# Kernel tuning notes

Measured on AMD Instinct MI355X. Metric: run time of the kernel, lower is better.

The kernel has to match this reference:

```python
"""YOCO-style hybrid decoder trunk: gated DeltaNet layers, then differential-attention layers sharing one K/V.

Layers [0, DEPTH//2) use gated DeltaNet linear attention (chunked). Each has a combined q/k/v/z/beta/alpha
projection, a causal depthwise conv on q/k/v, L2-normalised q/k, per-head decay and a gated per-head RMSNorm.
The residual stream after the last DeltaNet layer (including its MLP) is projected once to a shared K/V.
Layers [DEPTH//2, DEPTH) use causal NoPE differential attention on that K/V, each with its own query
projection, lambda and sub-LN. Every layer ends with a squared-ReLU MLP. Each sub-layer is post-normalised:
x <- LayerNorm(alpha*x + f(x)).

Input x: (BATCH, SEQ, D_MODEL) float32. Output: (BATCH, SEQ, D_MODEL).
"""
import math
import jax, jax.numpy as jnp
from jax import lax

D_MODEL = 2048
BATCH = 8
SEQ = 4096
DEPTH = 4

N_A_LAYERS = DEPTH // 2
N_B_LAYERS = DEPTH - N_A_LAYERS
GDN_HEADS = 16
GDN_DK = 128
GDN_DV = 128
GDN_QK_WIDTH = GDN_HEADS * GDN_DK
GDN_V_WIDTH = GDN_HEADS * GDN_DV
GDN_CONV_CH = 2 * GDN_QK_WIDTH + GDN_V_WIDTH
GDN_PROJ = GDN_CONV_CH + GDN_V_WIDTH + 2 * GDN_HEADS
CONV_WIDTH = 4
CHUNK = 64
GDN_EPS = 1e-6
DIFF_HEADS = 16
DIFF_DK = D_MODEL // DIFF_HEADS // 2
DIFF_DV = 2 * DIFF_DK
DIFF_Q_WIDTH = 2 * DIFF_HEADS * DIFF_DK
DIFF_V_WIDTH = DIFF_HEADS * DIFF_DV
Q_BLOCK = 128
SUBLN_EPS = 1e-5
D_FF = 4 * D_MODEL
ALPHA = (2 * DEPTH) ** 0.25
BETA = (8 * DEPTH) ** -0.25
LN_EPS = 1e-5


def layer_norm(x, g, b):
    xf = x.astype(jnp.float32)
    mu = jnp.mean(xf, axis=-1, keepdims=True)
    var = jnp.mean(jnp.square(xf - mu), axis=-1, keepdims=True)
    return ((xf - mu) * lax.rsqrt(var + LN_EPS) * g + b).astype(x.dtype)


def rms_norm(x, w, eps):
    xf = x.astype(jnp.float32)
    return (xf * lax.rsqrt(jnp.mean(jnp.square(xf), axis=-1, keepdims=True) + eps) * w).astype(x.dtype)


def l2_normalize(x):
    xf = x.astype(jnp.float32)
    return xf * lax.rsqrt(jnp.sum(jnp.square(xf), axis=-1, keepdims=True) + GDN_EPS)


def causal_conv_silu(u, w):
    S = u.shape[1]
    K = w.shape[0]
    up = jnp.pad(u, ((0, 0), (K - 1, 0), (0, 0)))
    y = up[:, 0:S] * w[0]
    for j in range(1, K):
        y = y + up[:, j:j + S] * w[j]
    return jax.nn.silu(y)


def gated_delta_rule_chunked(q, k, v, g, beta):
    """q,k: [B,H,S,dk] (unit-norm k, scaled q); v: [B,H,S,dv]; g (log decay), beta: [B,H,S].
    Recurrence S_t = exp(g_t) S_{t-1} (I - beta_t k_t k_t^T) + beta_t k_t v_t^T, o_t = S_t^T q_t."""
    B, H, S, dk = q.shape
    dv = v.shape[-1]
    N = S // CHUNK
    q = q.reshape(B, H, N, CHUNK, dk)
    k = k.reshape(B, H, N, CHUNK, dk)
    v = v.reshape(B, H, N, CHUNK, dv)
    beta = beta.reshape(B, H, N, CHUNK)
    g = jnp.cumsum(g.reshape(B, H, N, CHUNK), axis=-1)
    causal = jnp.tril(jnp.ones((CHUNK, CHUNK), dtype=bool))
    strict = jnp.tril(jnp.ones((CHUNK, CHUNK), dtype=bool), k=-1)
    decay = jnp.exp(jnp.where(causal, g[..., :, None] - g[..., None, :], -jnp.inf))
    k_beta = k * beta[..., None]
    lower = jnp.where(strict, jnp.einsum('bhnid,bhnjd->bhnij', k_beta, k) * decay, 0.0)
    tri = lower + jnp.eye(CHUNK, dtype=lower.dtype)
    rhs = jnp.concatenate([v * beta[..., None], k_beta * jnp.exp(g)[..., None]], axis=-1)
    sol = lax.linalg.triangular_solve(tri, rhs, left_side=True, lower=True, unit_diagonal=True)
    u, w = sol[..., :dv], sol[..., dv:]
    attn_intra = jnp.einsum('bhnid,bhnjd->bhnij', q, k) * decay

    def step(state, inp):
        q_n, k_n, u_n, w_n, g_n, a_n = inp
        v_new = u_n - jnp.einsum('bhck,bhkv->bhcv', w_n, state)
        o = (jnp.einsum('bhck,bhkv->bhcv', q_n * jnp.exp(g_n)[..., None], state)
             + jnp.einsum('bhij,bhjv->bhiv', a_n, v_new))
        g_last = g_n[..., -1]
        state = (state * jnp.exp(g_last)[..., None, None]
                 + jnp.einsum('bhck,bhcv->bhkv', k_n * jnp.exp(g_last[..., None] - g_n)[..., None], v_new))
        return state, o

    to_front = lambda t: jnp.moveaxis(t, 2, 0)
    xs = (to_front(q), to_front(k), to_front(u), to_front(w), to_front(g), to_front(attn_intra))
    state0 = jnp.zeros((B, H, dk, dv), jnp.float32)
    _, o = lax.scan(step, state0, xs)
    return jnp.moveaxis(o, 0, 2).reshape(B, H, S, dv)


def gated_deltanet(x, w_in, conv_w, a_log, dt_bias, norm_w, w_out):
    B, S, _ = x.shape
    p = x @ w_in
    qkv = causal_conv_silu(p[..., :GDN_CONV_CH], conv_w)
    z = p[..., GDN_CONV_CH:GDN_CONV_CH + GDN_V_WIDTH]
    b = p[..., GDN_CONV_CH + GDN_V_WIDTH:GDN_CONV_CH + GDN_V_WIDTH + GDN_HEADS]
    a = p[..., GDN_CONV_CH + GDN_V_WIDTH + GDN_HEADS:]
    q = l2_normalize(qkv[..., :GDN_QK_WIDTH].reshape(B, S, GDN_HEADS, GDN_DK)) * (GDN_DK ** -0.5)
    k = l2_normalize(qkv[..., GDN_QK_WIDTH:2 * GDN_QK_WIDTH].reshape(B, S, GDN_HEADS, GDN_DK))
    v = qkv[..., 2 * GDN_QK_WIDTH:].reshape(B, S, GDN_HEADS, GDN_DV).astype(jnp.float32)
    beta = jax.nn.sigmoid(b.astype(jnp.float32))
    g = -jnp.exp(a_log.astype(jnp.float32)) * jax.nn.softplus(a.astype(jnp.float32) + dt_bias.astype(jnp.float32))
    tr = lambda t: jnp.swapaxes(t, 1, 2)
    o = gated_delta_rule_chunked(tr(q), tr(k), tr(v), tr(g), tr(beta))
    o = jnp.swapaxes(o, 1, 2).astype(x.dtype)
    o = rms_norm(o, norm_w, GDN_EPS) * jax.nn.silu(z.reshape(B, S, GDN_HEADS, GDN_DV))
    return o.reshape(B, S, GDN_V_WIDTH) @ w_out


def shared_kv(x, w_kv):
    B, S, _ = x.shape
    kv = x @ w_kv
    k = kv[..., :DIFF_Q_WIDTH].reshape(B, S, DIFF_HEADS, 2, DIFF_DK).transpose(0, 2, 3, 1, 4)
    v = kv[..., DIFF_Q_WIDTH:].reshape(B, S, DIFF_HEADS, DIFF_DV).transpose(0, 2, 1, 3)
    return k, v


def diff_attention(x, w_q, lam_params, subln_w, w_o, k_sh, v_sh, lambda_init):
    B, S, _ = x.shape
    nb = S // Q_BLOCK
    q = (x @ w_q).reshape(B, S, DIFF_HEADS, 2, DIFF_DK).transpose(0, 2, 3, 1, 4)
    qb = q.reshape(B, DIFF_HEADS, 2, nb, Q_BLOCK, DIFF_DK).transpose(3, 0, 1, 2, 4, 5)
    lp = lam_params.astype(jnp.float32)
    lam = jnp.exp(jnp.sum(lp[0] * lp[1])) - jnp.exp(jnp.sum(lp[2] * lp[3])) + lambda_init
    k_pos = jnp.arange(S)
    scale = DIFF_DK ** -0.5

    def block(args):
        q_i, i = args
        s = jnp.einsum('bhcqd,bhckd->bhcqk', q_i, k_sh).astype(jnp.float32) * scale
        q_pos = i * Q_BLOCK + jnp.arange(Q_BLOCK)
        s = jnp.where(k_pos[None, :] <= q_pos[:, None], s, -jnp.inf)
        p = jax.nn.softmax(s, axis=-1)
        attn = p[:, :, 0] - lam * p[:, :, 1]
        return jnp.einsum('bhqk,bhkv->bhqv', attn.astype(v_sh.dtype), v_sh)

    o = lax.map(block, (qb, jnp.arange(nb)))
    o = o.transpose(1, 2, 0, 3, 4).reshape(B, DIFF_HEADS, S, DIFF_DV)
    o = rms_norm(o, subln_w, SUBLN_EPS) * (1.0 - lambda_init)
    return o.transpose(0, 2, 1, 3).reshape(B, S, DIFF_V_WIDTH) @ w_o


def sq_relu_mlp(x, w_up, w_down):
    return jnp.square(jax.nn.relu(x @ w_up)) @ w_down


def setup_inputs(seed: int = 0) -> dict:
    key = jax.random.key(seed)
    ks = jax.random.split(key, 16)
    nrm = lambda k, shape, scale: jax.random.normal(k, shape, jnp.float32) * scale
    x = nrm(ks[0], (BATCH, SEQ, D_MODEL), 1.0)
    gdn_w_in = nrm(ks[1], (N_A_LAYERS, D_MODEL, GDN_PROJ), D_MODEL ** -0.5)
    gdn_conv_w = nrm(ks[2], (N_A_LAYERS, CONV_WIDTH, GDN_CONV_CH), CONV_WIDTH ** -0.5)
    gdn_a_log = jnp.log(jax.random.uniform(ks[3], (N_A_LAYERS, GDN_HEADS), jnp.float32, 1.0, 16.0))
    dt = jnp.exp(jax.random.uniform(ks[4], (N_A_LAYERS, GDN_HEADS), jnp.float32, math.log(1e-3), math.log(1e-1)))
    gdn_dt_bias = dt + jnp.log(-jnp.expm1(-dt))
    gdn_norm_w = 1.0 + nrm(ks[5], (N_A_LAYERS, GDN_DV), 0.02)
    gdn_w_out = nrm(ks[6], (N_A_LAYERS, GDN_V_WIDTH, D_MODEL), GDN_V_WIDTH ** -0.5 * BETA)
    diff_w_q = nrm(ks[7], (N_B_LAYERS, D_MODEL, DIFF_Q_WIDTH), D_MODEL ** -0.5)
    diff_lambda = nrm(ks[8], (N_B_LAYERS, 4, DIFF_DK), 0.1)
    diff_subln_w = 1.0 + nrm(ks[9], (N_B_LAYERS, DIFF_DV), 0.02)
    diff_w_o = nrm(ks[10], (N_B_LAYERS, DIFF_V_WIDTH, D_MODEL), DIFF_V_WIDTH ** -0.5 * BETA)
    shared_w_kv = nrm(ks[11], (D_MODEL, DIFF_Q_WIDTH + DIFF_V_WIDTH), D_MODEL ** -0.5)
    mlp_w_up = nrm(ks[12], (DEPTH, D_MODEL, D_FF), D_MODEL ** -0.5)
    mlp_w_down = nrm(ks[13], (DEPTH, D_FF, D_MODEL), D_FF ** -0.5 * BETA)
    ln_g = 1.0 + nrm(ks[14], (DEPTH, 2, D_MODEL), 0.02)
    ln_b = nrm(ks[15], (DEPTH, 2, D_MODEL), 0.02)
    return {"x": x, "gdn_w_in": gdn_w_in, "gdn_conv_w": gdn_conv_w, "gdn_a_log": gdn_a_log,
            "gdn_dt_bias": gdn_dt_bias, "gdn_norm_w": gdn_norm_w, "gdn_w_out": gdn_w_out,
            "diff_w_q": diff_w_q, "diff_lambda": diff_lambda, "diff_subln_w": diff_subln_w,
            "diff_w_o": diff_w_o, "shared_w_kv": shared_w_kv, "mlp_w_up": mlp_w_up,
            "mlp_w_down": mlp_w_down, "ln_g": ln_g, "ln_b": ln_b}


def reference(x, gdn_w_in, gdn_conv_w, gdn_a_log, gdn_dt_bias, gdn_norm_w, gdn_w_out,
              diff_w_q, diff_lambda, diff_subln_w, diff_w_o, shared_w_kv, mlp_w_up,
              mlp_w_down, ln_g, ln_b):
    k_sh = None
    v_sh = None
    for l in range(DEPTH):
        if l < N_A_LAYERS:
            h = gated_deltanet(x, gdn_w_in[l], gdn_conv_w[l], gdn_a_log[l], gdn_dt_bias[l],
                               gdn_norm_w[l], gdn_w_out[l])
        else:
            j = l - N_A_LAYERS
            lambda_init = 0.8 - 0.6 * math.exp(-0.3 * l)
            h = diff_attention(x, diff_w_q[j], diff_lambda[j], diff_subln_w[j], diff_w_o[j],
                               k_sh, v_sh, lambda_init)
        x = layer_norm(ALPHA * x + h, ln_g[l, 0], ln_b[l, 0])
        x = layer_norm(ALPHA * x + sq_relu_mlp(x, mlp_w_up[l], mlp_w_down[l]), ln_g[l, 1], ln_b[l, 1])
        if l == N_A_LAYERS - 1:
            k_sh, v_sh = shared_kv(x, shared_w_kv)
    return x
```

## Files before the change

### kernel.hip

```cpp
#include <hip/hip_runtime.h>
#include <hip/hip_bf16.h>
#include <cstdio>
#include <cstdint>
#include <cmath>

namespace pg8 {
#define PG8_LAS __attribute__((address_space(3)))
typedef unsigned short bf16_t;
typedef short bf16x8 __attribute__((ext_vector_type(8)));
typedef float f32x4 __attribute__((ext_vector_type(4)));
typedef unsigned u32x4 __attribute__((ext_vector_type(4)));
constexpr int BM = 256, BK = 64, HALF = 128, HTB = HALF * BK * 2  , STAGE_BYTES = 8 * HTB, NXCD = 8, WGM = 8;

__host__ __device__ __forceinline__ int lds_byte(int r, int c) { const int st = (r >> 4) * 2 + (c >> 5), rr = r & 15, cc = c & 31, ob = rr * 64 + cc * 2; return st * 1024 + (ob ^ (((ob >> 9) & 1) << 5)); }
__host__ __device__ __forceinline__ void stage_rc(int b, int& R, int& C) { const int st = b / 1024, sb = b % 1024, swz = sb ^ (((sb >> 9) & 1) << 5); R = (st >> 1) * 16 + swz / 64; C = (st & 1) * 32 + (swz % 64) / 2; }
__host__ __device__ __forceinline__ int perm32(int rho) { const int n = rho >> 4, i = rho & 15; return 8 * (i >> 2) + 4 * n + (i & 3); }

struct Unit { int pm, pn; };
struct Gemm { const bf16_t* A; const bf16_t* Bt; int M, N, K, lda; };

struct StaticOrder {
    int nM, nN, nwg, G, c;
    __host__ __device__ void init(int M, int N, int G_, int c_) { nM = M / BM; nN = N / BM; nwg = nM * nN; G = G_; c = c_; }
    __host__ __device__ bool next(int i, Unit& u) const {
        const long L = (long)i * G + c; if (L >= nwg) return false;
        int wgid = (int)L; { const int q = nwg / NXCD, r = nwg % NXCD, xcd = wgid % NXCD, off = wgid / NXCD; wgid = (xcd < r ? xcd * (q + 1) : r * (q + 1) + (xcd - r) * q) + off; }
        const int nig = WGM * nN, gid = wgid / nig, fm = gid * WGM, gsz = (nM - fm) < WGM ? (nM - fm) : WGM;
        u.pm = fm + ((wgid % nig) % gsz); u.pn = (wgid % nig) / gsz; return true;
    }
    __device__ __forceinline__ void a_ready(const Unit&) const {}
    __device__ __forceinline__ void done(const Unit&) const {}
};

__device__ __forceinline__ unsigned cvt_pk_bf16(float lo, float hi) { unsigned r; asm volatile("v_cvt_pk_bf16_f32 %0, %1, %2" : "=v"(r) : "v"(lo), "v"(hi)); return r; }

template <int ACT> struct EpiStore {
    static constexpr bool PERM = true, AFTER_DRAIN = false;
    bf16_t* O; int ldc; int split_cols; size_t split_stride; int scale_tile; float scale0; bf16_t* halo;
    __device__ __forceinline__ void operator()(const f32x4 (&acc)[2][2][4][2], const Unit& u, int wr, int wc, int fr, int fq) const {
        const int row0 = u.pm * BM + wr * 64 + fr; int colt = u.pn * BM; bf16_t* base = O;
        int t = 0; if (split_cols) { t = colt / split_cols; base += (size_t)t * split_stride; colt -= t * split_cols; }
        const float sc = (t == scale_tile) ? scale0 : 1.f;
        const int col0 = colt + wc * 32 + 8 * fq;
#pragma unroll
        for (int ai = 0; ai < 2; ++ai)
#pragma unroll
            for (int m = 0; m < 4; ++m) { const int row = row0 + ai * HALF + m * 16; bf16_t* rowp = base + (size_t)row * ldc + col0;
#pragma unroll
                for (int bj = 0; bj < 2; ++bj) { f32x4 v0 = acc[ai][bj][m][0], v1 = acc[ai][bj][m][1];
                    if (ACT == 1) {
#pragma unroll
                        for (int e = 0; e < 4; ++e) { const float a = fmaxf(v0[e], 0.f), b = fmaxf(v1[e], 0.f); v0[e] = a * a; v1[e] = b * b; } }
                    v0 = v0 * sc; v1 = v1 * sc; u32x4 w; w.x = cvt_pk_bf16(v0[0], v0[1]); w.y = cvt_pk_bf16(v0[2], v0[3]); w.z = cvt_pk_bf16(v1[0], v1[1]); w.w = cvt_pk_bf16(v1[2], v1[3]);
                    if (O != nullptr) *(u32x4*)(rowp + bj * HALF) = w; else asm volatile("" :: "v"(w));
                    if (halo != nullptr && m == 3 && fr >= 13) { const int c = col0 + bj * HALF; if (c < 6144) *(u32x4*)(halo + ((size_t)(row >> 6) * 3 + (fr - 13)) * 6144 + c) = w; }
                } }
    }
};
struct EpiResid {
    static constexpr bool PERM = false, AFTER_DRAIN = false;
    const float* yin; float* yout; const float* mu; const float* rstd; const float* g; const float* b; int ldc; float alpha;
    __device__ __forceinline__ void operator()(const f32x4 (&acc)[2][2][4][2], const Unit& u, int wr, int wc, int fr, int fq) const {
        const int row0 = u.pm * BM + wr * 64 + fr; const int col0 = u.pn * BM + wc * 32 + 4 * fq;
#pragma unroll
        for (int ai = 0; ai < 2; ++ai)
#pragma unroll
            for (int m = 0; m < 4; ++m) { const int row = row0 + ai * HALF + m * 16; const float mr = mu[row], rs = rstd[row]; const size_t off = (size_t)row * ldc + col0;
#pragma unroll
                for (int bj = 0; bj < 2; ++bj)
#pragma unroll
                    for (int n = 0; n < 2; ++n) { const f32x4 yv = *(const f32x4*)(yin + off + bj * HALF + n * 16);
                        const f32x4 gv = *(const f32x4*)(g + col0 + bj * HALF + n * 16), bv = *(const f32x4*)(b + col0 + bj * HALF + n * 16);
                        const f32x4 xv = ((yv - mr) * rs) * gv + bv;
                        *(f32x4*)(yout + off + bj * HALF + n * 16) = xv * alpha + acc[ai][bj][m][n]; }
                if (m & 1) asm volatile("" ::: "memory"); }
    }
};

template <class Epi, class Sched, bool ALIGN_EPI = false, bool SP2 = false>
__device__ __forceinline__ void gemm_phase(PG8_LAS unsigned char* lds, const Gemm g, const Sched& S, const Epi& E) {
    int tid_ = threadIdx.x; asm volatile("" : "+v"(tid_));
    const int tid = tid_, wid = __builtin_amdgcn_readfirstlane(tid >> 6), lane = tid & 63, wr = wid >> 2, wc = wid & 3, fr = lane & 15, fq = lane >> 4;
    const int K = g.K, nt = K / BK, lda = g.lda;
    unsigned voffA[2], voffB[2];
#pragma unroll
    for (int i = 0; i < 2; ++i) { int R, C; stage_rc(tid * 16 + i * 8192, R, C); const int Rb = Epi::PERM ? ((R & ~31) + perm32(R & 31)) : R;
        voffA[i] = (unsigned)(R * lda + C) * 2u; voffB[i] = (unsigned)(Rb * K + C) * 2u; }
    const size_t kstep = (size_t)(BK * 2);
    const size_t hA = (size_t)HALF * lda * 2, hB = (size_t)HALF * K * 2;
    const size_t tA = 2 * hA, tB = 2 * hB;
    const unsigned ldsw = (unsigned)wid * 1024u;
    const int aoff = lds_byte(wr * 64 + fr, fq * 8), boff = lds_byte(wc * 32 + fr, fq * 8);
#define PG8_SA(b, h) (((b) * 2 + (h)) * HTB)
#define PG8_SB(b, h) ((4 + (b) * 2 + (h)) * HTB)
#define PG8_STAGE(bufoff, gbase, voff) do { _Pragma("unroll") for (int _i = 0; _i < 2; ++_i) \
        __builtin_amdgcn_global_load_lds((const unsigned*)((const char*)(gbase) + (voff)[_i]), (PG8_LAS unsigned*)(lds + (bufoff) + ldsw + _i * 8192), 16, 0, 0); } while (0)
#define PG8_LDA(dst, b, h) do { _Pragma("unroll") for (int m = 0; m < 4; ++m) _Pragma("unroll") for (int k = 0; k < 2; ++k) dst[m][k] = *(const PG8_LAS bf16x8*)(lds + PG8_SA(b, h) + aoff + m * 2048 + k * 1024); } while (0)
#define PG8_LDB(dst, b, h) do { _Pragma("unroll") for (int n = 0; n < 2; ++n) _Pragma("unroll") for (int k = 0; k < 2; ++k) dst[n][k] = *(const PG8_LAS bf16x8*)(lds + PG8_SB(b, h) + boff + n * 2048 + k * 1024); } while (0)
#define PG8_MMA(ai, bj, At, Bt) do { __builtin_amdgcn_s_setprio(1); _Pragma("unroll") for (int m = 0; m < 4; ++m) _Pragma("unroll") for (int n = 0; n < 2; ++n) _Pragma("unroll") for (int k = 0; k < 2; ++k) \
        acc[ai][bj][m][n] = __builtin_amdgcn_mfma_f32_16x16x32_bf16(Bt[n][k], At[m][k], acc[ai][bj][m][n], 0, 0, 0); __builtin_amdgcn_s_setprio(0); } while (0)
#define PG8_WAIT_V(n) asm volatile("s_waitcnt vmcnt(" #n ")" ::: "memory")
#define PG8_WAIT_L(n) asm volatile("s_waitcnt lgkmcnt(" #n ")" ::: "memory")
#define PG8_BAR __builtin_amdgcn_s_barrier()
#define PG8_SCHED __builtin_amdgcn_sched_barrier(0)
    Unit cur, nxt; int ui = 0;
    if (!S.next(0, cur)) return;
    f32x4 acc[2][2][4][2];
#pragma unroll
    for (int a = 0; a < 2; ++a)
#pragma unroll
        for (int b = 0; b < 2; ++b)
#pragma unroll
            for (int m = 0; m < 4; ++m)
#pragma unroll
                for (int n = 0; n < 2; ++n) acc[a][b][m][n] = (f32x4){0.f, 0.f, 0.f, 0.f};
    bf16x8 At[4][2], B0[2][2], B1[2][2];
    const char* cA = (const char*)g.A + (size_t)cur.pm * tA; const char* cB = (const char*)g.Bt + (size_t)cur.pn * tB;
    S.a_ready(cur);
    if constexpr (SP2) {
        PG8_STAGE(PG8_SB(0, 0), cB, voffB); PG8_STAGE(PG8_SB(0, 1), cB + hB, voffB); PG8_STAGE(PG8_SA(0, 0), cA, voffA); PG8_STAGE(PG8_SA(0, 1), cA + hA, voffA);
        if (wr == 1) PG8_BAR;
        PG8_WAIT_V(2); PG8_BAR;
        PG8_STAGE(PG8_SB(1, 0), cB + kstep, voffB); PG8_STAGE(PG8_SA(1, 0), cA + kstep, voffA); PG8_STAGE(PG8_SB(1, 1), cB + hB + kstep, voffB);
        PG8_WAIT_V(6); PG8_BAR;
    } else {
        PG8_STAGE(PG8_SB(0, 0), cB, voffB); PG8_STAGE(PG8_SA(0, 0), cA, voffA); PG8_STAGE(PG8_SB(0, 1), cB + hB, voffB); PG8_STAGE(PG8_SA(0, 1), cA + hA, voffA);
        if (wr == 1) PG8_BAR;
        PG8_WAIT_V(4); PG8_BAR;
        PG8_STAGE(PG8_SB(1, 0), cB + kstep, voffB); PG8_STAGE(PG8_SA(1, 0), cA + kstep, voffA); PG8_STAGE(PG8_SB(1, 1), cB + hB + kstep, voffB);
        PG8_WAIT_V(6); PG8_BAR;
    }
    for (;;) {
        const bool has_next = S.next(ui + 1, nxt);
        const char* nA = has_next ? (const char*)g.A + (size_t)nxt.pm * tA : cA; const char* nB = has_next ? (const char*)g.Bt + (size_t)nxt.pn * tB : cB;
        for (int t = 0; t < nt; t += 2) {
            const bool last = (t == nt - 2);
            const char* a1 = cA + (size_t)(t + 1) * kstep;
            const char* a2 = last ? nA : cA + (size_t)(t + 2) * kstep; const char* b2 = last ? nB : cB + (size_t)(t + 2) * kstep;
            const char* a3 = a2 + kstep; const char* b3 = b2 + kstep;
            if (last && has_next) S.a_ready(nxt);
            if constexpr (SP2) {
            PG8_LDB(B0, 0, 0); PG8_LDB(B1, 0, 1); PG8_SCHED; PG8_LDA(At, 0, 0); PG8_STAGE(PG8_SA(1, 1), a1 + hA, voffA);
            PG8_WAIT_V(8); PG8_WAIT_L(0); PG8_BAR; PG8_MMA(0, 0, At, B0); PG8_MMA(0, 1, At, B1); PG8_BAR; PG8_SCHED;
            PG8_LDA(At, 0, 1); PG8_STAGE(PG8_SB(0, 0), b2, voffB); PG8_STAGE(PG8_SB(0, 1), b2 + hB, voffB); PG8_STAGE(PG8_SA(0, 0), a2, voffA);
            PG8_WAIT_V(8); PG8_WAIT_L(0); PG8_BAR; PG8_MMA(1, 0, At, B0); PG8_MMA(1, 1, At, B1); PG8_BAR; PG8_SCHED;
            PG8_LDB(B0, 1, 0); PG8_LDB(B1, 1, 1); PG8_SCHED; PG8_LDA(At, 1, 0); PG8_STAGE(PG8_SA(0, 1), a2 + hA, voffA);
            PG8_WAIT_V(8); PG8_WAIT_L(0); PG8_BAR; PG8_MMA(0, 0, At, B0); PG8_MMA(0, 1, At, B1); PG8_BAR; PG8_SCHED;
            PG8_LDA(At, 1, 1); PG8_STAGE(PG8_SB(1, 0), b3, voffB); PG8_STAGE(PG8_SB(1, 1), b3 + hB, voffB); PG8_STAGE(PG8_SA(1, 0), a3, voffA);
            PG8_WAIT_V(8); PG8_WAIT_L(0); PG8_BAR; PG8_MMA(1, 0, At, B0); PG8_MMA(1, 1, At, B1); PG8_BAR; PG8_SCHED;
            } else {
            PG8_LDB(B0, 0, 0); PG8_SCHED; PG8_LDA(At, 0, 0); PG8_STAGE(PG8_SA(1, 1), a1 + hA, voffA);
            PG8_WAIT_L(8); PG8_BAR; PG8_WAIT_L(0); PG8_MMA(0, 0, At, B0); PG8_BAR; PG8_SCHED;
            PG8_LDB(B1, 0, 1); PG8_STAGE(PG8_SB(0, 0), b2, voffB);
            PG8_BAR; PG8_WAIT_L(0); PG8_MMA(0, 1, At, B1); PG8_BAR;
            PG8_LDA(At, 0, 1); PG8_STAGE(PG8_SA(0, 0), a2, voffA);
            PG8_BAR; PG8_WAIT_L(0); PG8_MMA(1, 0, At, B0); PG8_BAR; PG8_SCHED;
            PG8_STAGE(PG8_SB(0, 1), b2 + hB, voffB);
            PG8_WAIT_V(6); PG8_BAR; PG8_MMA(1, 1, At, B1); PG8_BAR;
            PG8_LDB(B0, 1, 0); PG8_SCHED; PG8_LDA(At, 1, 0); PG8_STAGE(PG8_SA(0, 1), a2 + hA, voffA);
            PG8_WAIT_L(8); PG8_BAR; PG8_WAIT_L(0); PG8_MMA(0, 0, At, B0); PG8_BAR; PG8_SCHED;
            PG8_LDB(B1, 1, 1); PG8_STAGE(PG8_SB(1, 0), b3, voffB);
            PG8_BAR; PG8_WAIT_L(0); PG8_MMA(0, 1, At, B1); PG8_BAR;
            PG8_LDA(At, 1, 1); PG8_STAGE(PG8_SA(1, 0), a3, voffA);
            PG8_BAR; PG8_WAIT_L(0); PG8_MMA(1, 0, At, B0); PG8_BAR; PG8_SCHED;
            PG8_STAGE(PG8_SB(1, 1), b3 + hB, voffB);
            PG8_WAIT_V(6); PG8_BAR; PG8_MMA(1, 1, At, B1); PG8_BAR;
            }
        }
        if constexpr (ALIGN_EPI) { if (wr == 0) PG8_BAR; }
        if constexpr (!Epi::AFTER_DRAIN) { E(acc, cur, wr, wc, fr, fq); S.done(cur); }
        if (!has_next) break;
#pragma unroll
        for (int a = 0; a < 2; ++a)
#pragma unroll
            for (int b = 0; b < 2; ++b)
#pragma unroll
                for (int m = 0; m < 4; ++m)
#pragma unroll
                    for (int n = 0; n < 2; ++n) acc[a][b][m][n] = (f32x4){0.f, 0.f, 0.f, 0.f};
        cur = nxt; cA = nA; cB = nB; ++ui;
        if constexpr (ALIGN_EPI) { if (wr == 1) PG8_BAR; }
    }
    PG8_WAIT_V(0);
    if constexpr (!ALIGN_EPI) { if (wr == 0) PG8_BAR; }
    PG8_BAR;
#undef PG8_SA
#undef PG8_SB
#undef PG8_STAGE
#undef PG8_LDA
#undef PG8_LDB
#undef PG8_MMA
#undef PG8_WAIT_V
#undef PG8_WAIT_L
#undef PG8_BAR
#undef PG8_SCHED
}
}
namespace dattn {
using bf16=__hip_bfloat16;
using bf16x8=__attribute__((ext_vector_type(8)))short;
using s16x4=__attribute__((ext_vector_type(4)))short;
using f32x16=__attribute__((ext_vector_type(16)))float;
using u32x4=__attribute__((ext_vector_type(4)))unsigned;
constexpr int SEQ=4096,DM=2048,HDV=128;
constexpr int NW=8,QBLK=32,QB=128,KVBLK=64,NQB=SEQ/QB;
__device__ __forceinline__ int crow(int r,int hi){return (r&3)+8*(r>>2)+4*hi;}
#define SBAR() __builtin_amdgcn_sched_barrier(0)
__device__ __forceinline__ void cmask(f32x16&p0,f32x16&p1,int jb,int qrel,int hi){
  const float NEG=-INFINITY; int kb=64*jb+4*hi;
  #pragma unroll
  for(int r=0;r<16;++r){int kv=kb+(r&3)+8*(r>>2); if(kv>qrel)p0[r]=NEG; if(kv+32>qrel)p1[r]=NEG;}
}
constexpr float C2=0.125f*1.4426950408889634f;
constexpr int NSLOT=3, SLOTB=16384;
constexpr int LDS_K=0, LDS_V=NSLOT*SLOTB, LDS_WS=2*NSLOT*SLOTB, LDS_BYTES=LDS_WS+NW*64*4;
__device__ __forceinline__ void glds16(const void*gsrc,unsigned lds_dst){unsigned keep;
  asm volatile("s_mov_b32 %0, m0\n\ts_mov_b32 m0, %2\n\ts_nop 0\n\tglobal_load_lds_dwordx4 %1, off\n\ts_mov_b32 m0, %0":"=&s"(keep):"v"(gsrc),"s"(lds_dst):"memory");}
__device__ __forceinline__ float max3f(float a,float b,float c){float r;asm("v_max3_f32 %0, %1, %2, %3":"=v"(r):"v"(a),"v"(b),"v"(c));return r;}
__device__ __forceinline__ float max2f(float a,float b){float r;asm("v_max_f32_e32 %0, %1, %2":"=v"(r):"v"(a),"v"(b));return r;}
__device__ __forceinline__ float fadd_s(float a,float b){float r;asm("v_add_f32_e32 %0, %1, %2":"=v"(r):"v"(a),"v"(b));return r;}
__device__ __forceinline__ float fsub_s(float a,float b){float r;asm("v_sub_f32_e32 %0, %1, %2":"=v"(r):"v"(a),"v"(b));return r;}
typedef float f32x2_t __attribute__((ext_vector_type(2))); typedef __bf16 bf16x2_t __attribute__((ext_vector_type(2)));
__device__ __forceinline__ unsigned cvtpk_s(float lo,float hi){f32x2_t v={lo,hi};bf16x2_t b=__builtin_convertvector(v,bf16x2_t);return __builtin_bit_cast(unsigned,b);}
#define WAIT_BAR(N) asm volatile("s_waitcnt vmcnt(" #N ") lgkmcnt(0)\n\ts_barrier":::"memory")
typedef __attribute__((address_space(3))) const char* lds_cptr;
typedef short v4i16_t __attribute__((ext_vector_type(4)));
__device__ __forceinline__ void qkt(f32x16&p0,f32x16&p1,const char*kb,const bf16x8*qr){ const f32x16 negm=f32x16{};
  #pragma unroll
  for(int d0=0;d0<4;++d0){
    const bf16x8 b0=*reinterpret_cast<const bf16x8*>(kb+d0*2048);
    const bf16x8 b1=*reinterpret_cast<const bf16x8*>(kb+d0*2048+512);
    if(d0==0){p0=__builtin_amdgcn_mfma_f32_32x32x16_bf16(b0,qr[0],negm,0,0,0);p1=__builtin_amdgcn_mfma_f32_32x32x16_bf16(b1,qr[0],negm,0,0,0);}
    else{p0=__builtin_amdgcn_mfma_f32_32x32x16_bf16(b0,qr[d0],p0,0,0,0);p1=__builtin_amdgcn_mfma_f32_32x32x16_bf16(b1,qr[d0],p1,0,0,0);}}
}
__device__ __forceinline__ void kload8(bf16x8*kf,lds_cptr kp){
  kf[0]=*(const __attribute__((address_space(3))) bf16x8*)(kp);      kf[1]=*(const __attribute__((address_space(3))) bf16x8*)(kp+512);
  kf[2]=*(const __attribute__((address_space(3))) bf16x8*)(kp+2048); kf[3]=*(const __attribute__((address_space(3))) bf16x8*)(kp+2560);
  kf[4]=*(const __attribute__((address_space(3))) bf16x8*)(kp+4096); kf[5]=*(const __attribute__((address_space(3))) bf16x8*)(kp+4608);
  kf[6]=*(const __attribute__((address_space(3))) bf16x8*)(kp+6144); kf[7]=*(const __attribute__((address_space(3))) bf16x8*)(kp+6656);
}
__device__ __forceinline__ void kload2(bf16x8*kf,lds_cptr kp,int j){ kf[2*j]=*(const __attribute__((address_space(3))) bf16x8*)(kp+j*2048); kf[2*j+1]=*(const __attribute__((address_space(3))) bf16x8*)(kp+j*2048+512); }
__device__ __forceinline__ s16x4 vtr(lds_cptr p){ return __builtin_bit_cast(s16x4,__builtin_amdgcn_ds_read_tr16_b64_v4i16((__attribute__((address_space(3))) v4i16_t*)p)); }
__device__ __forceinline__ float rowmax(const f32x16&p0,const f32x16&p1){
  float a=max3f(p0[0],p0[1],p1[0]),b=max3f(p0[2],p0[3],p1[1]);a=max3f(a,p1[2],p1[3]);
  #pragma unroll
  for(int r=4;r<16;r+=4){a=max3f(a,p0[r],p0[r+1]);b=max3f(b,p0[r+2],p0[r+3]);a=max3f(a,p1[r],p1[r+1]);b=max3f(b,p1[r+2],p1[r+3]);}
  const float m=max2f(a,b);
  auto rr=__builtin_amdgcn_permlane32_swap(__float_as_uint(m),__float_as_uint(m),false,false);
  return max2f(__uint_as_float(rr[0]),__uint_as_float(rr[1]));
}
__device__ __forceinline__ void pv(f32x16*o,int vb,bf16x8 pa0,bf16x8 pa1,bf16x8 pa2,bf16x8 pa3){
  #pragma unroll
  for(int d0=0;d0<4;++d0){s16x4 lo[4],hi[4];
    #pragma unroll
    for(int ks=0;ks<4;++ks){
      asm volatile("ds_read_b64_tr_b16 %0,%1 offset:%c2":"=&v"(lo[ks]):"v"(vb),"i"(d0*4096+ks*1024):"memory");
      asm volatile("ds_read_b64_tr_b16 %0,%1 offset:%c2":"=&v"(hi[ks]):"v"(vb),"i"(d0*4096+ks*1024+512):"memory");}
    asm volatile("s_waitcnt lgkmcnt(0)":::"memory");SBAR();
    #define PK(k) (bf16x8){lo[k][0],lo[k][1],lo[k][2],lo[k][3],hi[k][0],hi[k][1],hi[k][2],hi[k][3]}
    o[d0]=__builtin_amdgcn_mfma_f32_32x32x16_bf16(pa0,PK(0),o[d0],0,0,0);
    o[d0]=__builtin_amdgcn_mfma_f32_32x32x16_bf16(pa1,PK(1),o[d0],0,0,0);
    o[d0]=__builtin_amdgcn_mfma_f32_32x32x16_bf16(pa2,PK(2),o[d0],0,0,0);
    o[d0]=__builtin_amdgcn_mfma_f32_32x32x16_bf16(pa3,PK(3),o[d0],0,0,0);
    #undef PK
  }
}

struct Params { const bf16* Q; const bf16* K; const bf16* V; bf16* O; const float* subln_w; float lam, post; };
template<int THRL> __device__ __forceinline__ void unit(int b,int h,int qb,const Params&P,char*shm){
  int tid_=threadIdx.x; asm volatile("":"+v"(tid_));
  const int tid=tid_,lane=tid&63,r32=lane&31,hi=lane>>5; const int wid=__builtin_amdgcn_readfirstlane(tid>>6);
  const int cmp=wid&1,rbk=wid>>1;
  const long rowbase=(long)b*SEQ; const int q0=qb*QB;
  const bf16*Qw=P.Q+(rowbase+q0+rbk*QBLK)*DM+h*HDV+cmp*64;
  const bf16*Kh=P.K+rowbase*DM+h*HDV,*Vh=P.V+rowbase*DM+h*HDV;
  const unsigned lds0=(unsigned)(uintptr_t)shm;
  float*wsf=(float*)(shm+LDS_WS)+wid*64;
  const bf16*ksrc=Kh+(long)lane*DM+wid*8;
  const bf16*vsrc=Vh+(long)(16*(wid&3)+(lane>>2))*DM+(wid>>2)*32+(lane&3)*8;
  const unsigned kdst=lds0+LDS_K+wid*1024, vdst=lds0+LDS_V+wid*1024;
  #define DMA_K(t,slot) do{ glds16(ksrc+(long)(t)*KVBLK*DM,(unsigned)__builtin_amdgcn_readfirstlane(kdst+(slot))); glds16(ksrc+(long)(t)*KVBLK*DM+64,(unsigned)__builtin_amdgcn_readfirstlane(kdst+(slot)+8192)); }while(0)
  #define DMA_V(t,slot) do{ glds16(vsrc+(long)(t)*KVBLK*DM,(unsigned)__builtin_amdgcn_readfirstlane(vdst+(slot))); glds16(vsrc+(long)(t)*KVBLK*DM+64,(unsigned)__builtin_amdgcn_readfirstlane(vdst+(slot)+8192)); }while(0)
  const int vb0=(int)(lds0+LDS_V)+((lane>>4)&1)*32+(lane&3)*8+(4*hi+((lane&15)>>2))*64;
  bf16x8 kf[8];
  const lds_cptr shm3=(lds_cptr)shm; const lds_cptr kp0=shm3+LDS_K+(cmp*8+hi)*1024+r32*16; const lds_cptr vp0=shm3+LDS_V+((lane>>4)&1)*32+(lane&3)*8+(4*hi+((lane&15)>>2))*64;
  const char*Kbase=shm+LDS_K+(cmp*8+hi)*1024+r32*16;
  const int NT=(q0+QB)/KVBLK;
  DMA_K(0,0);DMA_V(0,0);DMA_K(1,SLOTB);
  bf16x8 qr[4];
  #pragma unroll
  for(int d0=0;d0<4;++d0)qr[d0]=*reinterpret_cast<const bf16x8*>(&Qw[(long)r32*DM+d0*16+hi*8]);
  float mhat=0.f,l_reg=0.f;f32x16 o[4];o[0]=f32x16{};o[1]=f32x16{};o[2]=f32x16{};o[3]=f32x16{};const f32x16 zero16=f32x16{};
  const int qrel=rbk*QBLK+r32;
  #define CMASK(P0,P1,t) do{int jb_=(t)-(NT-2); if(jb_>=0)cmask(P0,P1,jb_,qrel,hi);}while(0)
  bool resc=false;
  #define START(P0,P1) do{ const float rm=rowmax(P0,P1); resc=false; \
    { const float dl=rm; mhat=fadd_s(mhat,dl); \
      _Pragma("unroll") for(int r=0;r<16;++r){P0[r]=fsub_s(P0[r],dl);P1[r]=fsub_s(P1[r],dl);} } \
    _Pragma("unroll") for(int r=0;r<16;++r)P0[r]=__builtin_amdgcn_exp2f(P0[r]); }while(0)
  #define RESC() do{ if(resc){ asm volatile("s_waitcnt lgkmcnt(0)":::"memory"); \
      _Pragma("unroll") for(int d_=0;d_<4;++d_) _Pragma("unroll") for(int r=0;r<16;++r)o[d_][r]*=wsf[crow(r,hi)]; } }while(0)
  f32x16 pA0,pA1,pB0,pB1;
  int sl_prev=0,sl_cur=0,sl_next=SLOTB;
  #define ROT() do{sl_prev=sl_cur;sl_cur=sl_next;sl_next=(sl_next==(NSLOT-1)*SLOTB)?0:sl_next+SLOTB;}while(0)
  DMA_K(2,2*SLOTB);
  WAIT_BAR(6);
  qkt(pA0,pA1,Kbase,qr);asm volatile("s_nop 15\n\ts_nop 7":"+v"(pA0),"+v"(pA1));CMASK(pA0,pA1,0);
  START(pA0,pA1);
  _Pragma("unroll") for(int r=0;r<16;++r)pA1[r]=__builtin_amdgcn_exp2f(pA1[r]);
  WAIT_BAR(0);
  DMA_K(3,0);DMA_V(1,SLOTB);
  ROT();
  kload8(kf,kp0+sl_cur);
  if(NT>2){WAIT_BAR(4);}else{WAIT_BAR(0);}
  s16x4 vlo[4],vhi[4]; u32x4 pw0,pw1,pw2,pw3;
  #define PKW(P,B) cvtpk_s(P[B],P[B+1])
  #define PAF(k) __builtin_bit_cast(bf16x8,pw##k)
  #define VFR(i) (bf16x8){vlo[i][0],vlo[i][1],vlo[i][2],vlo[i][3],vhi[i][0],vhi[i][1],vhi[i][2],vhi[i][3]}
  #define PIN(x) asm volatile("":"+v"(x))
  #define MX3(a,b,c) __builtin_fmaxf(__builtin_fmaxf((a),(b)),(c))
  #define GAPA(MF,A0,A1,A2,A3,W0,W1,PW) do{ MF; sacc+=A0; sacc+=A1; sacc+=A2; sacc+=A3; PIN(sacc); W0; W1; PIN(PW); SBAR(); }while(0)
  #define EX(v) __builtin_amdgcn_exp2f((v)-mhat)
  #define VOFF(f) ((((f)&3)*4096)+(((f)>>2)*1024))
  #define VRD(i,f) do{ vlo[i]=vtr(vp_+VOFF(f)); vhi[i]=vtr(vp_+VOFF(f)+512); }while(0)
  #define GAPB(MF,X,B) do{ MF; X[B]=EX(X[B]); X[B+1]=EX(X[B+1]); PIN(X); SBAR(); }while(0)
  #define GAPBV(MF,X,B,i,f) do{ MF; X[B]=EX(X[B]); X[B+1]=EX(X[B+1]); PIN(X); VRD(i,f); SBAR(); }while(0)
  #define KRD(G,j) do{ if(G){ kload2(kf,kp0+sl_next,j); SBAR(); } }while(0)
  #define PVM(d,k,i) o[d]=__builtin_amdgcn_mfma_f32_32x32x16_bf16(PAF(k),VFR(i),o[d],0,0,0)
  #define STEP(C0,C1,P0,P1,t,GK,GV,GL) do{ SBAR(); \
    const lds_cptr vp_=vp0+sl_prev; \
    float sacc=(P0[0]+P0[1]); \
    GAPA(C0=__builtin_amdgcn_mfma_f32_32x32x16_bf16(kf[0],qr[0],zero16,0,0,0), P0[2],P0[3],P0[4],P0[5],     pw0[0]=PKW(P0,0), pw0[1]=PKW(P0,2), pw0); \
    GAPA(C1=__builtin_amdgcn_mfma_f32_32x32x16_bf16(kf[1],qr[0],zero16,0,0,0), P0[6],P0[7],P0[8],P0[9],     pw0[2]=PKW(P0,4), pw0[3]=PKW(P0,6), pw0); \
    GAPA(C0=__builtin_amdgcn_mfma_f32_32x32x16_bf16(kf[2],qr[1],C0,0,0,0),   P0[10],P0[11],P0[12],P0[13], pw1[0]=PKW(P0,8), pw1[1]=PKW(P0,10), pw1); \
    GAPA(C1=__builtin_amdgcn_mfma_f32_32x32x16_bf16(kf[3],qr[1],C1,0,0,0),   P0[14],P0[15],P1[0],P1[1],   pw1[2]=PKW(P0,12),pw1[3]=PKW(P0,14), pw1); \
    VRD(0,0); SBAR(); GAPA(C0=__builtin_amdgcn_mfma_f32_32x32x16_bf16(kf[4],qr[2],C0,0,0,0),   P1[2],P1[3],P1[4],P1[5],     pw2[0]=PKW(P1,0), pw2[1]=PKW(P1,2), pw2); \
    VRD(1,1); SBAR(); GAPA(C1=__builtin_amdgcn_mfma_f32_32x32x16_bf16(kf[5],qr[2],C1,0,0,0),   P1[6],P1[7],P1[8],P1[9],     pw2[2]=PKW(P1,4), pw2[3]=PKW(P1,6), pw2); \
    VRD(2,2); SBAR(); GAPA(C0=__builtin_amdgcn_mfma_f32_32x32x16_bf16(kf[6],qr[3],C0,0,0,0),   P1[10],P1[11],P1[12],P1[13], pw3[0]=PKW(P1,8), pw3[1]=PKW(P1,10), pw3); \
    VRD(3,3); SBAR(); GAPA(C1=__builtin_amdgcn_mfma_f32_32x32x16_bf16(kf[7],qr[3],C1,0,0,0),   P1[14],P1[15],0.f,0.f,       pw3[2]=PKW(P1,12),pw3[3]=PKW(P1,14), pw3); \
    l_reg+=sacc; \
    if(GK){DMA_K((t)+3,sl_cur);} if(GV){DMA_V((t)+1,sl_next);} \
    CMASK(C0,C1,t); \
    { float a=MX3(C0[0],C0[1],C1[0]),b=MX3(C0[2],C0[3],C1[1]); a=MX3(a,C1[2],C1[3]); \
      _Pragma("unroll") for(int r=4;r<16;r+=4){a=MX3(a,C0[r],C0[r+1]);b=MX3(b,C0[r+2],C0[r+3]);a=MX3(a,C1[r],C1[r+1]);b=MX3(b,C1[r+2],C1[r+3]);} \
      float rm=__builtin_fmaxf(a,b); { auto rr=__builtin_amdgcn_permlane32_swap(__float_as_uint(rm),__float_as_uint(rm),false,false); rm=__builtin_fmaxf(__uint_as_float(rr[0]),__uint_as_float(rr[1])); } \
      rm-=mhat; resc=false; \
      if(__builtin_expect(__any(rm>(float)THRL),0)){ const float dl=__builtin_fmaxf(rm,0.f); mhat+=dl; \
        const float f=__builtin_amdgcn_exp2f(-dl); l_reg*=f; if(hi==0)wsf[r32]=f; resc=true; } } \
    SBAR(); \
    GAPBV(PVM(0,0,0),C0,0, 0,4);  GAPBV(PVM(1,0,1),C0,2, 1,5);  GAPBV(PVM(2,0,2),C0,4, 2,6);  GAPBV(PVM(3,0,3),C0,6, 3,7); \
    GAPBV(PVM(0,1,0),C0,8, 0,8);  GAPBV(PVM(1,1,1),C0,10,1,9);  GAPBV(PVM(2,1,2),C0,12,2,10); GAPBV(PVM(3,1,3),C0,14,3,11); \
    KRD(GL,0); GAPBV(PVM(0,2,0),C1,0, 0,12); KRD(GL,1); GAPBV(PVM(1,2,1),C1,2, 1,13); KRD(GL,2); GAPBV(PVM(2,2,2),C1,4, 2,14); KRD(GL,3); GAPBV(PVM(3,2,3),C1,6, 3,15); \
    GAPB(PVM(0,3,0),C1,8); GAPB(PVM(1,3,1),C1,10); GAPB(PVM(2,3,2),C1,12); GAPB(PVM(3,3,3),C1,14); \
    }while(0)
  int t=1;
  #undef CMASK
  #define CMASK(P0,P1,t) do{}while(0)
  for(;t+3<NT;t+=2){
    STEP(pB0,pB1,pA0,pA1,t,true,true,true);     WAIT_BAR(4); RESC(); ROT();
    STEP(pA0,pA1,pB0,pB1,t+1,true,true,true);   WAIT_BAR(4); RESC(); ROT();
  }
  #undef CMASK
  #define CMASK(P0,P1,t) do{int jb_=(t)-(NT-2); if(jb_>=0)cmask(P0,P1,jb_,qrel,hi);}while(0)
  #define ENDW(tt) do{ if((tt)+3<NT){WAIT_BAR(4);} else if((tt)+2<NT){WAIT_BAR(2);} else {WAIT_BAR(0);} }while(0)
  for(;t+1<NT;t+=2){
    STEP(pB0,pB1,pA0,pA1,t,(t+3<NT),(t+1<NT),(t+1<NT));       ENDW(t);   RESC(); ROT();
    STEP(pA0,pA1,pB0,pB1,t+1,(t+4<NT),(t+2<NT),(t+2<NT));     ENDW(t+1); RESC(); ROT();
  }
  STEP(pB0,pB1,pA0,pA1,NT-1,false,false,false); RESC();
  { float sacc=pB0[0]+pB0[1]; _Pragma("unroll") for(int r=2;r<16;++r)sacc+=pB0[r]; _Pragma("unroll") for(int r=0;r<16;++r)sacc+=pB1[r]; l_reg+=sacc;
    pw0=(u32x4){PKW(pB0,0),PKW(pB0,2),PKW(pB0,4),PKW(pB0,6)};pw1=(u32x4){PKW(pB0,8),PKW(pB0,10),PKW(pB0,12),PKW(pB0,14)};pw2=(u32x4){PKW(pB1,0),PKW(pB1,2),PKW(pB1,4),PKW(pB1,6)};pw3=(u32x4){PKW(pB1,8),PKW(pB1,10),PKW(pB1,12),PKW(pB1,14)};
    SBAR(); pv(o,vb0+sl_cur,PAF(0),PAF(1),PAF(2),PAF(3)); }
  #undef PKW
  #undef PAF
  #undef VFR
  #undef PIN
  #undef MX3
  #undef GAPA
  #undef GAPB
  #undef GAPBV
  #undef EX
  #undef VOFF
  #undef VRD
  #undef KRD
  #undef PVM
  #undef STEP
  #undef ENDW
  {auto rr=__builtin_amdgcn_permlane32_swap(__float_as_uint(l_reg),__float_as_uint(l_reg),false,false);l_reg=__uint_as_float(rr[0])+__uint_as_float(rr[1]);}
  if(hi==0)wsf[32+r32]=l_reg;asm volatile("s_waitcnt lgkmcnt(0)":::"memory");
  float rli[16];
  #pragma unroll
  for(int r=0;r<16;++r)rli[r]=__builtin_amdgcn_rcpf(wsf[32+crow(r,hi)]);
  asm volatile("s_waitcnt lgkmcnt(0)\n\ts_barrier":::"memory");
  { bf16*stg=(bf16*)(shm)+wid*4096;
    #pragma unroll
    for(int r=0;r<16;++r){const int orow=crow(r,hi);
      #pragma unroll
      for(int d0=0;d0<4;++d0)stg[orow*128+d0*32+r32]=__float2bfloat16(o[d0][r]*rli[r]);} }
  asm volatile("s_waitcnt lgkmcnt(0)\n\ts_barrier":::"memory");
  { const bf16*s0=(const bf16*)(shm)+(wid&~1)*4096; const bf16*s1=s0+4096;
    bf16*Ow=P.O+(rowbase+q0+rbk*QBLK)*DM+h*HDV; const int ch=lane&15;
    const float4 wa=*(const float4*)(P.subln_w+ch*8), wb=*(const float4*)(P.subln_w+ch*8+4);
    #pragma unroll
    for(int i=0;i<4;++i){ const int row=16*cmp+4*i+(lane>>4);
      const u32x4 a=*(const u32x4*)(s0+row*128+ch*8), bq=*(const u32x4*)(s1+row*128+ch*8);
      float d[8];
      #pragma unroll
      for(int k=0;k<4;++k){ const unsigned ua=a[k],ub=bq[k];
        d[2*k]=__uint_as_float(ua<<16)-P.lam*__uint_as_float(ub<<16); d[2*k+1]=__uint_as_float(ua&0xffff0000u)-P.lam*__uint_as_float(ub&0xffff0000u); }
      float s=0.f;
      #pragma unroll
      for(int k=0;k<8;++k)s+=d[k]*d[k];
      s+=__shfl_xor(s,1);s+=__shfl_xor(s,2);s+=__shfl_xor(s,4);s+=__shfl_xor(s,8);
      const float rs=P.post*__builtin_amdgcn_rsqf(s*(1.f/128.f)+1e-5f);
      u32x4 w; w[0]=cvtpk_s(d[0]*rs*wa.x,d[1]*rs*wa.y); w[1]=cvtpk_s(d[2]*rs*wa.z,d[3]*rs*wa.w); w[2]=cvtpk_s(d[4]*rs*wb.x,d[5]*rs*wb.y); w[3]=cvtpk_s(d[6]*rs*wb.z,d[7]*rs*wb.w);
      *(u32x4*)(Ow+(long)row*DM+ch*8)=w; } }
  asm volatile("s_waitcnt lgkmcnt(0)\n\ts_barrier":::"memory");
  #undef DMA_K
  #undef DMA_V
  #undef CMASK
  #undef START
  #undef RESC
  #undef ROT
}
constexpr int ATTN_LDS_BYTES=LDS_BYTES;
template<int THRL=8> __device__ __forceinline__ void phase(char*lds,const Params&P,int grid,int block){
  const int vcu=(grid%8==0)?(block%8)*(grid/8)+block/8:block;
  for(int v=vcu;v<256;v+=grid){ const int bh=v>>1,p=v&1;
    for(int i=0;i<16;++i){ const int s=2*(i>>1)+p; const int qb=(i&1)?31-s:s; unit<THRL>(bh>>4,bh&15,qb,P,lds); } }
}
#undef SBAR
#undef WAIT_BAR
}
constexpr int NWAVES = 8;
#ifndef MK_PER_PHASE
#define MK_PER_PHASE 0
#endif

constexpr int BATCH = 8, SEQ = 4096, DMODEL = 2048, MROWS = BATCH * SEQ, DFF = 8192, NHEADS = 16, HD = 128;
constexpr int GDN_PROJ = 8224, GDN_MAIN = 8192, CONVC = 6144, NCG = MROWS / 64;
constexpr float ALPHA_RES = 1.6817928305074292f;
constexpr float LN_EPS = 1e-5f, GDN_EPS = 1e-6f, SUBLN_EPS = 1e-5f;
constexpr int N_PHASES = 39;

constexpr size_t MiB = 1u << 20;
constexpr size_t WS_CTL = 0, CTL_ZERO_BYTES = 1 * MiB;
constexpr size_t WS_ONES = 1 * MiB, WS_ZEROS = WS_ONES + 8192, WS_MU = WS_ONES + 65536, WS_RSTD = WS_MU + 131072;
constexpr size_t WS_BETA = 2 * MiB, WS_G = 4 * MiB;
constexpr size_t WS_HALO = 9 * MiB;
constexpr size_t WS_WA = 27 * MiB, WS_WB = 60 * MiB;
constexpr size_t WS_ATTN = 27 * MiB;
constexpr size_t WS_XB = 92 * MiB;
constexpr size_t WS_Y = 220 * MiB;
constexpr size_t WS_R1 = 476 * MiB;
constexpr size_t WS_END = 988 * MiB;
constexpr size_t QTR = 128 * MiB;
constexpr int CW_TMO = 0;
constexpr int CW_BAR = 4096;

constexpr int RING_OFF = 0, RING_BYTES = 131072;
constexpr int LDSCTL_OFF = RING_BYTES, MISC_OFF = LDSCTL_OFF + 320;
constexpr int LDS_BYTES = 147456;
static_assert(MISC_OFF + 128 <= LDS_BYTES, "LDS map");

#define GAS __attribute__((address_space(1)))
#define LAS __attribute__((address_space(3)))
typedef unsigned short bf16;
typedef unsigned v4u __attribute__((ext_vector_type(4)));
typedef unsigned v2u __attribute__((ext_vector_type(2)));
typedef float f32x4 __attribute__((ext_vector_type(4)));
typedef float f32x16 __attribute__((ext_vector_type(16)));
typedef short bf16x8 __attribute__((ext_vector_type(8)));
typedef GAS unsigned gu32;
typedef GAS unsigned long long gu64;
#define RLX_AGENT __ATOMIC_RELAXED, __HIP_MEMORY_SCOPE_AGENT
#define LDS_WAIT() asm volatile("s_waitcnt lgkmcnt(0)" ::: "memory")
#define VM_WAIT() asm volatile("s_waitcnt vmcnt(0)" ::: "memory")
#define WG_BAR() asm volatile("s_waitcnt lgkmcnt(0)\n\ts_barrier" ::: "memory")
typedef float f32x2_t_ __attribute__((ext_vector_type(2))); typedef __bf16 bf16x2_t_ __attribute__((ext_vector_type(2)));
__device__ __forceinline__ unsigned pk2(float lo, float hi) { f32x2_t_ v = {lo, hi}; bf16x2_t_ b = __builtin_convertvector(v, bf16x2_t_); return __builtin_bit_cast(unsigned, b); }
__device__ __forceinline__ unsigned f2bf(float f) { return pk2(f, 0.f) & 0xffffu; }
__device__ __forceinline__ float bflo(unsigned w) { return __builtin_bit_cast(float, w << 16); }
__device__ __forceinline__ float bfhi(unsigned w) { return __builtin_bit_cast(float, w & 0xffff0000u); }
__device__ __forceinline__ float bf2f(bf16 h) { return __builtin_bit_cast(float, (unsigned)h << 16); }
__device__ __forceinline__ float fast_exp(float x) { return __builtin_amdgcn_exp2f(x * 1.4426950408889634f); }
__device__ __forceinline__ float silu_f(float x) { return x * __builtin_amdgcn_rcpf(1.f + __expf(-x)); }

#define XB_TMO      128
#define XB_XCNT(j)  (256  + 64 * (j))
#define XB_XSUB(j)  (1280 + 64 * (j))
#define XB_XGEN(j)  (2304 + 64 * (j))
#define XB_TOP      3328
#define XB_TOPGEN   3392
#define XCD_BAR_WORDS 3456
#define XB_SPIN_CAP (1u << 18)

__device__ __forceinline__ unsigned xb_ld(unsigned* p)              { return __hip_atomic_load(p, __ATOMIC_RELAXED, __HIP_MEMORY_SCOPE_AGENT); }
__device__ __forceinline__ unsigned xb_add(unsigned* p, unsigned v) { return __hip_atomic_fetch_add(p, v, __ATOMIC_RELAXED, __HIP_MEMORY_SCOPE_AGENT); }
__device__ __forceinline__ unsigned xb_xcc_id() { return (unsigned)__builtin_amdgcn_s_getreg((3 << 11) | 20) & 0xFu; }
#define XB_SPIN(cond, bar) do { unsigned _sp = 0; while (cond) { __builtin_amdgcn_s_sleep(1); \
    if ((++_sp & 255u) == 0u) { if (xb_ld(&(bar)[XB_TMO])) break; if (_sp > XB_SPIN_CAP) { atomicAdd(&(bar)[XB_TMO], 1u); break; } } } } while (0)

struct XcdBarrier {
    unsigned* bar; unsigned x;
    volatile LAS unsigned* st;
};
__device__ __forceinline__ XcdBarrier xcd_barrier_post(unsigned* bar, volatile LAS unsigned* st) {
    XcdBarrier b; b.bar = bar; b.x = xb_xcc_id(); b.st = st;
    if (threadIdx.x == 0) (void)xb_add(&bar[XB_XCNT(b.x)], 1u);
    return b;
}
__device__ __forceinline__ void xcd_barrier_complete(unsigned* bar, unsigned x, unsigned& nloc, unsigned& nx) {
    const unsigned G = gridDim.x * gridDim.y * gridDim.z;
    unsigned sum, cnt, mine, sp = 0u;
    for (;;) {
        sum = 0u; cnt = 0u; mine = 0u;
#pragma unroll
        for (unsigned j = 0; j < 16; ++j) { const unsigned c = xb_ld(&bar[XB_XCNT(j)]); sum += c; cnt += (c > 0u) ? 1u : 0u; mine = (j == x) ? c : mine; }
        if (sum == G) break;
        __builtin_amdgcn_s_sleep(1);
        if ((++sp & 255u) == 0u) { if (xb_ld(&bar[XB_TMO])) break; if (sp > XB_SPIN_CAP) { atomicAdd(&bar[XB_TMO], 1u); break; } }
    }
    nloc = mine > 0u ? mine : 1u; nx = cnt > 0u ? cnt : 1u;
}
__device__ __forceinline__ void xcd_barrier(const XcdBarrier& b) {
    asm volatile("s_waitcnt vmcnt(0)" ::: "memory");
    __syncthreads();
    if (threadIdx.x == 0) {
        unsigned* bar = b.bar;
        __builtin_amdgcn_s_waitcnt(0);
        unsigned nloc = b.st[0], nx = b.st[1];
        if (nloc == 0u) { xcd_barrier_complete(bar, b.x, nloc, nx); b.st[0] = nloc; b.st[1] = nx; }
        const unsigned old = xb_add(&bar[XB_XSUB(b.x)], 1u);
        const unsigned gen = old / nloc;
        if (old + 1u == (gen + 1u) * nloc) {
            __builtin_amdgcn_fence(__ATOMIC_RELEASE, "agent");
            asm volatile("s_waitcnt vmcnt(0)" ::: "memory");
            const unsigned og = xb_add(&bar[XB_TOP], 1u);
            const unsigned tg = og / nx;
            if (og + 1u == (tg + 1u) * nx) xb_add(&bar[XB_TOPGEN], 1u);
            else XB_SPIN(xb_ld(&bar[XB_TOPGEN]) == tg, bar);
            __builtin_amdgcn_fence(__ATOMIC_ACQUIRE, "agent");
            xb_add(&bar[XB_XGEN(b.x)], 1u);
            asm volatile("s_waitcnt vmcnt(0)" ::: "memory");
        } else {
            XB_SPIN(xb_ld(&bar[XB_XGEN(b.x)]) == gen, bar);
            __builtin_amdgcn_fence(__ATOMIC_ACQUIRE, "agent");
            asm volatile("s_waitcnt vmcnt(0)" ::: "memory");
        }
    }
    __syncthreads();
}

__device__ __forceinline__ float wave_sum(float v) {
#pragma unroll
    for (int o = 1; o < 64; o <<= 1) v += __shfl_xor(v, o);
    return v;
}
__device__ __forceinline__ float sum16(float v) {
    v += __shfl_xor(v, 1); v += __shfl_xor(v, 2); v += __shfl_xor(v, 4); v += __shfl_xor(v, 8); return v;
}
__device__ __forceinline__ void transpose_item(const float* W, int K, int ldw, int n_begin, int nblk, bf16* WT, int row_off, LAS float* scr, int item, int lane) {
    const int kb = item / nblk, nb = item % nblk, k0 = 64 * kb, n0 = 32 * nb;
    float wv[32];
#pragma unroll
    for (int i = 0; i < 32; ++i) wv[i] = W[(size_t)(k0 + 2 * i + (lane >> 5)) * ldw + n_begin + n0 + (lane & 31)];
#pragma unroll
    for (int i = 0; i < 32; ++i) scr[(2 * i + (lane >> 5)) * 33 + (lane & 31)] = wv[i];
    LDS_WAIT(); asm volatile("" ::: "memory");
    const int c = lane & 7;
#pragma unroll
    for (int j = 0; j < 4; ++j) { const int n = (lane >> 3) + 8 * j; const LAS float* s = scr + (8 * c) * 33 + n;
        v4u o; o.x = pk2(s[0 * 33], s[1 * 33]); o.y = pk2(s[2 * 33], s[3 * 33]); o.z = pk2(s[4 * 33], s[5 * 33]); o.w = pk2(s[6 * 33], s[7 * 33]);
        *(GAS v4u*)(WT + (size_t)(row_off + n0 + n) * K + k0 + 8 * c) = o; }
    LDS_WAIT(); asm volatile("" ::: "memory");
}
__device__ __forceinline__ void convert_w(LAS unsigned char* lds, int gw, int NGW, int wave, int lane, const float* W, int K, int ldw, int n_begin, int ncols, bf16* WT, int row_off) {
    LAS float* scr = (LAS float*)(lds + RING_OFF + wave * 16384);
    const int nblk = ncols / 32, nitems = (K / 64) * nblk;
    for (int it = gw; it < nitems; it += NGW) transpose_item(W, K, ldw, n_begin, nblk, WT, row_off, scr, it, lane);
}
__device__ __forceinline__ void row_to_bf16(const float* xrow, bf16* orow, int lane) {
    const GAS f32x4* xr = (const GAS f32x4*)xrow + lane; GAS v2u* o8 = (GAS v2u*)orow + lane;
#pragma unroll
    for (int j = 0; j < 8; ++j) { const f32x4 v = xr[64 * j]; v2u w; w.x = pk2(v.x, v.y); w.y = pk2(v.z, v.w); o8[64 * j] = w; }
}
__device__ __forceinline__ void ln_row(const float* yrow, const float* g, const float* b, float* mu, float* rstd, bf16* xbrow, float* outrow, int lane) {
    const GAS f32x4* yr = (const GAS f32x4*)yrow + lane;
    f32x4 v[8]; float s = 0.f;
#pragma unroll
    for (int j = 0; j < 8; ++j) { v[j] = yr[64 * j]; s += (v[j].x + v[j].y) + (v[j].z + v[j].w); }
    const float mean = wave_sum(s) * (1.f / DMODEL); float s2 = 0.f;
#pragma unroll
    for (int j = 0; j < 8; ++j) { v[j] = v[j] - mean; s2 += (v[j].x * v[j].x + v[j].y * v[j].y) + (v[j].z * v[j].z + v[j].w * v[j].w); }
    const float rs = 1.f / sqrtf(wave_sum(s2) * (1.f / DMODEL) + LN_EPS);
    if (lane == 0) { *mu = mean; *rstd = rs; }
    const GAS f32x4* gr = (const GAS f32x4*)g + lane; const GAS f32x4* br = (const GAS f32x4*)b + lane;
#pragma unroll
    for (int j = 0; j < 8; ++j) { const f32x4 o = (v[j] * rs) * gr[64 * j] + br[64 * j];
        if (xbrow) { v2u w; w.x = pk2(o.x, o.y); w.y = pk2(o.z, o.w); ((GAS v2u*)xbrow + lane)[64 * j] = w; }
        if (outrow) ((GAS f32x4*)outrow + lane)[64 * j] = o; }
}

__device__ __forceinline__ void ln_pass(const float* y, const float* g, const float* b, float* mu, float* rstd, bf16* xb, float* outf, int gw, int NGW, int lane) {
    for (int m = gw; m < MROWS; m += 2 * NGW) {
        const int m1 = m + NGW;
        if (m1 >= MROWS) { ln_row(y + (size_t)m * DMODEL, g, b, mu + m, rstd + m, xb ? xb + (size_t)m * DMODEL : nullptr, outf ? outf + (size_t)m * DMODEL : nullptr, lane); continue; }
        const GAS f32x4* y0 = (const GAS f32x4*)(y + (size_t)m * DMODEL) + lane; const GAS f32x4* y1 = (const GAS f32x4*)(y + (size_t)m1 * DMODEL) + lane;
        f32x4 v0[8], v1[8]; float s0 = 0.f, s1 = 0.f;
#pragma unroll
        for (int j = 0; j < 8; ++j) { v0[j] = y0[64 * j]; v1[j] = y1[64 * j]; }
#pragma unroll
        for (int j = 0; j < 8; ++j) { s0 += (v0[j].x + v0[j].y) + (v0[j].z + v0[j].w); s1 += (v1[j].x + v1[j].y) + (v1[j].z + v1[j].w); }
#pragma unroll
        for (int o = 1; o < 64; o <<= 1) { s0 += __shfl_xor(s0, o); s1 += __shfl_xor(s1, o); }
        const float mean0 = s0 * (1.f / DMODEL), mean1 = s1 * (1.f / DMODEL); float q0 = 0.f, q1 = 0.f;
#pragma unroll
        for (int j = 0; j < 8; ++j) { v0[j] = v0[j] - mean0; v1[j] = v1[j] - mean1;
            q0 += (v0[j].x * v0[j].x + v0[j].y * v0[j].y) + (v0[j].z * v0[j].z + v0[j].w * v0[j].w); q1 += (v1[j].x * v1[j].x + v1[j].y * v1[j].y) + (v1[j].z * v1[j].z + v1[j].w * v1[j].w); }
#pragma unroll
        for (int o = 1; o < 64; o <<= 1) { q0 += __shfl_xor(q0, o); q1 += __shfl_xor(q1, o); }
        const float rs0 = 1.f / sqrtf(q0 * (1.f / DMODEL) + LN_EPS), rs1 = 1.f / sqrtf(q1 * (1.f / DMODEL) + LN_EPS);
        if (lane == 0) { mu[m] = mean0; rstd[m] = rs0; mu[m1] = mean1; rstd[m1] = rs1; }
        const GAS f32x4* gr = (const GAS f32x4*)g + lane; const GAS f32x4* br = (const GAS f32x4*)b + lane;
#pragma unroll
        for (int j = 0; j < 8; ++j) { const f32x4 gg = gr[64 * j], bb = br[64 * j]; const f32x4 o0 = (v0[j] * rs0) * gg + bb, o1 = (v1[j] * rs1) * gg + bb;
            if (xb) { v2u w0, w1; w0.x = pk2(o0.x, o0.y); w0.y = pk2(o0.z, o0.w); w1.x = pk2(o1.x, o1.y); w1.y = pk2(o1.z, o1.w);
                ((GAS v2u*)(xb + (size_t)m * DMODEL) + lane)[64 * j] = w0; ((GAS v2u*)(xb + (size_t)m1 * DMODEL) + lane)[64 * j] = w1; }
            if (outf) { ((GAS f32x4*)(outf + (size_t)m * DMODEL) + lane)[64 * j] = o0; ((GAS f32x4*)(outf + (size_t)m1 * DMODEL) + lane)[64 * j] = o1; } }
    }
}
#define MFMA32(a, b, c) __builtin_amdgcn_mfma_f32_32x32x16_bf16((a), (b), (c), 0, 0, 0)

__device__ __forceinline__ void ba_proj(const bf16* xb, const bf16* wt  , const float* a_log, const float* dt_bias, float* beta, float* g, int gw, int NGW, int lane) {
    const int r32 = lane & 31, hi = lane >> 5;
    for (int wu = gw; wu < MROWS / 32; wu += NGW) {
        const bf16* ap = xb + (size_t)(wu * 32 + r32) * DMODEL + 8 * hi; const bf16* bp = wt + (size_t)(GDN_MAIN + r32) * DMODEL + 8 * hi;
        f32x16 acc = {};
#pragma unroll 1
        for (int s0 = 0; s0 < DMODEL / 16; s0 += 8) {
            bf16x8 a[8], b[8];
#pragma unroll
            for (int s = 0; s < 8; ++s) { a[s] = *(const bf16x8*)(ap + (s0 + s) * 16); b[s] = *(const bf16x8*)(bp + (s0 + s) * 16); }
#pragma unroll
            for (int s = 0; s < 8; ++s) acc = MFMA32(a[s], b[s], acc);
        }
        const int j = r32 & 15; const float al = -__expf(a_log[j]), db = dt_bias[j];
#pragma unroll
        for (int r = 0; r < 16; ++r) { const int t = wu * 32 + (r & 3) + 8 * (r >> 2) + 4 * hi; const float v = acc[r];
            if (r32 < 16) beta[(size_t)t * 16 + j] = __builtin_amdgcn_rcpf(1.f + __expf(-v));
            else { const float z = v + db; const float sp = z > 20.f ? z : log1pf(__expf(z)); g[(size_t)t * 16 + j] = al * sp; } }
    }
}

#ifndef PROBE_G2_NOSCAT
#define PROBE_G2_NOSCAT 0
#endif
typedef short bf16x4 __attribute__((ext_vector_type(4)));
#define MFMA16K16(a, b, c) __builtin_amdgcn_mfma_f32_16x16x16bf16_1k((a), (b), (c), 0, 0, 0)
constexpr int G2_TS = 136;
constexpr int G2_AS = 68, G2_ANS = 72;
constexpr int G2_A = 0, G2_GC = G2_A + 64 * G2_AS * 4, G2_BT = G2_GC + 256, G2_AN = G2_BT + 256, G2_TB = G2_AN + 64 * G2_ANS * 2, G2_Q = G2_TB + 2048, G2_K = G2_Q + 64 * G2_TS * 2, G2_V = G2_K + 64 * G2_TS * 2,
              G2_W = G2_V + 64 * G2_TS * 2, G2_END = G2_W + 64 * G2_TS * 2;
static_assert(G2_END <= RING_BYTES, "G2 LDS");
__device__ __forceinline__ bf16x4 pack4(f32x4 v) { v2u w; w.x = pk2(v[0], v[1]); w.y = pk2(v[2], v[3]); return __builtin_bit_cast(bf16x4, w); }
__device__ __forceinline__ void gdn_chunk_phase(LAS unsigned char* lds, bf16* p, const bf16* halo, const float* beta, float* g, bf16* wbuf, bf16* attn, const float* conv_w, int vcu, int G, bf16* palt = nullptr) {
#define G2_ST(off) ((palt ? palt + ((size_t)(off) & 0x7ffffffull) : p + (size_t)(off)))
    int tid_ = threadIdx.x; asm volatile("" : "+v"(tid_));
    const int tid0 = tid_, lane0 = tid0 & 63, wid0 = __builtin_amdgcn_readfirstlane(tid0 >> 6);
    LAS bf16* Qs = (LAS bf16*)(lds + G2_Q); LAS bf16* Ks = (LAS bf16*)(lds + G2_K); LAS bf16* Vs = (LAS bf16*)(lds + G2_V); LAS bf16* Ws = (LAS bf16*)(lds + G2_W);
    LAS float* As = (LAS float*)(lds + G2_A); LAS float* gcs = (LAS float*)(lds + G2_GC); LAS float* bts = (LAS float*)(lds + G2_BT);
    LAS bf16* An = (LAS bf16*)(lds + G2_AN); LAS bf16* Tb = (LAS bf16*)(lds + G2_TB);
    asm volatile("" : "+v"(Qs), "+v"(Ks), "+v"(Vs), "+v"(Ws), "+v"(As), "+v"(gcs), "+v"(bts), "+v"(An), "+v"(Tb));
    v4u rawv[3][5]; float gpre = 0.f, bpre = 0.f;
#define G2_LOAD_RAW(uu, LN, WD) do { const int cg_ = (uu) >> 4, h_ = (uu) & 15, n_ = cg_ & 63; const size_t r0_ = (size_t)cg_ * 64; const int cgp_l = (LN) & 15, tA_l = 8 * (WD) + 2 * ((LN) >> 4); \
        _Pragma("unroll") for (int X = 0; X < 3; ++X) { const int col_ = X * 2048 + h_ * HD + 8 * cgp_l; \
            _Pragma("unroll") for (int rr = 0; rr < 5; ++rr) { const int rel = tA_l - 3 + rr; v4u v = {0u, 0u, 0u, 0u}; \
                if (rel >= 0) v = *(const v4u*)(p + (r0_ + rel) * GDN_MAIN + col_); \
                else if (n_ > 0) v = *(const v4u*)(halo + ((size_t)(cg_ - 1) * 3 + (rel + 3)) * CONVC + col_); \
                rawv[X][rr] = v; } } \
        if ((WD) == 0) { gpre = g[(r0_ + (LN)) * 16 + h_]; bpre = beta[(r0_ + (LN)) * 16 + h_]; } } while (0)
    if (vcu < NCG * NHEADS) G2_LOAD_RAW(vcu, lane0, wid0);
    for (int u = vcu; u < NCG * NHEADS; u += G) {
        const int cg = u >> 4, h = u & 15; const size_t row0 = (size_t)cg * 64;
        int tl_ = tid0; asm volatile("" : "+v"(tl_));
        const int tid = tl_, lane = tid & 63, wid = __builtin_amdgcn_readfirstlane(tid >> 6), r32 = lane & 31, hi = lane >> 5;
        {
            const int cgp = lane & 15, sub = lane >> 4, tA = 8 * wid + 2 * sub;
#pragma unroll
            for (int X = 0; X < 3; ++X) {
                const int col = X * 2048 + h * HD + 8 * cgp;
                float raw[5][8];
                asm volatile("" : "+v"(rawv[X][0]), "+v"(rawv[X][1]), "+v"(rawv[X][2]), "+v"(rawv[X][3]), "+v"(rawv[X][4]));
#pragma unroll
                for (int rr = 0; rr < 5; ++rr) { const v4u v = rawv[X][rr];
                    raw[rr][0] = bflo(v.x); raw[rr][1] = bfhi(v.x); raw[rr][2] = bflo(v.y); raw[rr][3] = bfhi(v.y); raw[rr][4] = bflo(v.z); raw[rr][5] = bfhi(v.z); raw[rr][6] = bflo(v.w); raw[rr][7] = bfhi(v.w); }
                float o0[8], o1[8];
#pragma unroll
                for (int c = 0; c < 8; ++c) { o0[c] = 0.f; o1[c] = 0.f; }
#pragma unroll
                for (int j = 0; j < 4; ++j) { const f32x4 wa = *(const f32x4*)(conv_w + (size_t)j * CONVC + col), wb = *(const f32x4*)(conv_w + (size_t)j * CONVC + col + 4);
#pragma unroll
                    for (int c = 0; c < 8; ++c) { const float w = c < 4 ? wa[c] : wb[c - 4]; o0[c] += w * raw[j][c]; o1[c] += w * raw[j + 1][c]; } }
                float s0 = 0.f, s1 = 0.f;
#pragma unroll
                for (int c = 0; c < 8; ++c) { o0[c] = silu_f(o0[c]); o1[c] = silu_f(o1[c]); s0 += o0[c] * o0[c]; s1 += o1[c] * o1[c]; }
                if (X < 2) { s0 = sum16(s0); s1 = sum16(s1); const float sc = X == 0 ? 0.08838834764831845f : 1.f; const float f0 = sc * __builtin_amdgcn_rsqf(s0 + GDN_EPS), f1 = sc * __builtin_amdgcn_rsqf(s1 + GDN_EPS);
#pragma unroll
                    for (int c = 0; c < 8; ++c) { o0[c] *= f0; o1[c] *= f1; } }
                LAS bf16* T = X == 0 ? Qs : (X == 1 ? Ks : Vs);
                v4u w0, w1; w0.x = pk2(o0[0], o0[1]); w0.y = pk2(o0[2], o0[3]); w0.z = pk2(o0[4], o0[5]); w0.w = pk2(o0[6], o0[7]);
                w1.x = pk2(o1[0], o1[1]); w1.y = pk2(o1[2], o1[3]); w1.z = pk2(o1[4], o1[5]); w1.w = pk2(o1[6], o1[7]);
                *(LAS v4u*)(T + tA * G2_TS + 8 * cgp) = w0; *(LAS v4u*)(T + (tA + 1) * G2_TS + 8 * cgp) = w1;
                asm volatile("" ::: "memory");
            }
            if (wid == 0) {
                float gv = gpre;
#pragma unroll
                for (int o = 1; o < 64; o <<= 1) { const float t = __shfl_up(gv, o); if (lane >= o) gv += t; }
                gcs[lane] = gv; bts[lane] = bpre; if (!palt) g[(row0 + lane) * 16 + h] = gv;
            }
        }
        __syncthreads();
        if (u + G < NCG * NHEADS) G2_LOAD_RAW(u + G, lane, wid);
        {
            const int rb = (wid >> 1) & 1, cb = wid & 1; const bool isA = wid < 4;
            f32x16 acc = {};
            if (!(rb == 0 && cb == 1)) {
                const LAS bf16* Ar = (isA ? Ks : Qs) + (32 * rb + r32) * G2_TS + 8 * hi; const LAS bf16* Br = Ks + (32 * cb + r32) * G2_TS + 8 * hi;
#pragma unroll
                for (int s = 0; s < 8; ++s) acc = MFMA32(*(const LAS bf16x8*)(Ar + 16 * s), *(const LAS bf16x8*)(Br + 16 * s), acc);
            }
            const int j = 32 * cb + r32; const float gj = gcs[j];
            bf16* at = palt ? palt + (((size_t)u * 4096 + 0x4000000ull) & 0x7ffffffull) : attn + (size_t)u * 4096;
#pragma unroll
            for (int r = 0; r < 16; ++r) { const int i = 32 * rb + (r & 3) + 8 * (r >> 2) + 4 * hi; const float gi = gcs[i];
                if (isA) { const float d = (i > j) ? __expf(gi - gj) : 0.f; const float a = (i > j) ? bts[i] * acc[r] * d : 0.f; As[i * G2_AS + j] = a; An[i * G2_ANS + j] = (bf16)f2bf(-a); }
                else { const float d = (i >= j) ? __expf(gi - gj) : 0.f; const bf16 av = (bf16)f2bf((i >= j) ? acc[r] * d : 0.f); if (!(PROBE_G2_NOSCAT && palt)) at[i * 64 + j] = av; else asm volatile("" :: "v"(av)); } }
        }
        __syncthreads();
        if (wid == 0) {
            const int b = lane >> 4, c = lane & 15; float t[16];
            const LAS float* Ab = As + (16 * b) * G2_AS + 16 * b;
#pragma unroll
            for (int i = 0; i < 16; ++i) {
                float ti = (i == c) ? 1.f : 0.f;
#pragma unroll
                for (int j4 = 0; j4 < (i + 3) / 4; ++j4) { const f32x4 a = *(const LAS f32x4*)(Ab + i * G2_AS + 4 * j4);
#pragma unroll
                    for (int k = 0; k < 4; ++k) if (4 * j4 + k < i) ti -= a[k] * t[4 * j4 + k]; }
                t[i] = ti;
            }
#pragma unroll
            for (int i = 0; i < 16; ++i) Tb[b * 256 + i * 16 + c] = (bf16)f2bf(t[i]);
        } else if (wid < 5) {
            const int tt = tid - 64, cgp = tt & 15, r0 = tt >> 4;
#pragma unroll
            for (int r = 0; r < 4; ++r) { const int i = r0 + 16 * r; const float e = __expf(gcs[i]); const v4u v = *(const LAS v4u*)(Qs + i * G2_TS + 8 * cgp); v4u w;
                w.x = pk2(bflo(v.x) * e, bfhi(v.x) * e); w.y = pk2(bflo(v.y) * e, bfhi(v.y) * e); w.z = pk2(bflo(v.z) * e, bfhi(v.z) * e); w.w = pk2(bflo(v.w) * e, bfhi(v.w) * e);
                *(v4u*)G2_ST((row0 + i) * GDN_MAIN + h * HD + 8 * cgp) = w; }
        } else {
            const float gl = gcs[63];
            for (int task = tid - 320; task < 256; task += 192) { const int dk = task & 127, th = task >> 7;
                bf16* dst = G2_ST((row0 + (dk >> 1)) * GDN_MAIN + 2048 + h * HD + (dk & 1) * 64 + 32 * th);
#pragma unroll
                for (int q = 0; q < 4; ++q) { float v[8];
#pragma unroll
                    for (int k = 0; k < 8; ++k) { const int tk = 32 * th + 8 * q + k; v[k] = bf2f(Ks[tk * G2_TS + dk]) * __expf(gl - gcs[tk]); }
                    v4u w; w.x = pk2(v[0], v[1]); w.y = pk2(v[2], v[3]); w.z = pk2(v[4], v[5]); w.w = pk2(v[6], v[7]); if (!(PROBE_G2_NOSCAT && palt)) *(v4u*)(dst + 8 * q) = w; else asm volatile("" :: "v"(w)); } }
        }
        __syncthreads();
        {
            const int nl = lane & 15, q = lane >> 4; const bool isK = wid >= 4;
            float rsc[16];
#pragma unroll
            for (int b = 0; b < 4; ++b)
#pragma unroll
                for (int r = 0; r < 4; ++r) { const int row = 16 * b + 4 * q + r; rsc[4 * b + r] = isK ? bts[row] * __expf(gcs[row]) : bts[row]; }
            bf16x4 Tq[4], Aq[6];
#pragma unroll
            for (int b = 0; b < 4; ++b) Tq[b] = *(const LAS bf16x4*)(Tb + b * 256 + nl * 16 + 4 * q);
            Aq[0] = *(const LAS bf16x4*)(An + (16 + nl) * G2_ANS + 4 * q);
            Aq[1] = *(const LAS bf16x4*)(An + (32 + nl) * G2_ANS + 4 * q);      Aq[2] = *(const LAS bf16x4*)(An + (32 + nl) * G2_ANS + 16 + 4 * q);
            Aq[3] = *(const LAS bf16x4*)(An + (48 + nl) * G2_ANS + 4 * q);      Aq[4] = *(const LAS bf16x4*)(An + (48 + nl) * G2_ANS + 16 + 4 * q);   Aq[5] = *(const LAS bf16x4*)(An + (48 + nl) * G2_ANS + 32 + 4 * q);
#pragma unroll
            for (int t = 0; t < 2; ++t) {
                const int cc = 32 * (wid & 3) + 16 * t + nl;
                const LAS bf16* src = (isK ? Ks : Vs) + cc;
                f32x4 R[4];
#pragma unroll
                for (int b = 0; b < 4; ++b)
#pragma unroll
                    for (int r = 0; r < 4; ++r) R[b][r] = rsc[4 * b + r] * bf2f(src[(16 * b + 4 * q + r) * G2_TS]);
                const f32x4 z4 = {0.f, 0.f, 0.f, 0.f};
                const f32x4 y0 = MFMA16K16(Tq[0], pack4(R[0]), z4); const bf16x4 y0b = pack4(y0);
                f32x4 c1 = MFMA16K16(Aq[0], y0b, R[1]);
                const f32x4 y1 = MFMA16K16(Tq[1], pack4(c1), z4); const bf16x4 y1b = pack4(y1);
                f32x4 c2 = MFMA16K16(Aq[1], y0b, R[2]); c2 = MFMA16K16(Aq[2], y1b, c2);
                const f32x4 y2 = MFMA16K16(Tq[2], pack4(c2), z4); const bf16x4 y2b = pack4(y2);
                f32x4 c3 = MFMA16K16(Aq[3], y0b, R[3]); c3 = MFMA16K16(Aq[4], y1b, c3); c3 = MFMA16K16(Aq[5], y2b, c3);
                const f32x4 y3 = MFMA16K16(Tq[3], pack4(c3), z4); const bf16x4 y3b = pack4(y3);
                if (!isK) {
                    bf16* dst = G2_ST((row0 + (cc & 63)) * GDN_MAIN + 4096 + h * HD + (cc >> 6) * 64 + 4 * q);
                    if (!(PROBE_G2_NOSCAT && palt)) { *(bf16x4*)(dst) = y0b; *(bf16x4*)(dst + 16) = y1b; *(bf16x4*)(dst + 32) = y2b; *(bf16x4*)(dst + 48) = y3b; } else asm volatile("" :: "v"(y0b), "v"(y1b), "v"(y2b), "v"(y3b));
                } else {
#pragma unroll
                    for (int r = 0; r < 4; ++r) { Ws[(4 * q + r) * G2_TS + cc] = (bf16)y0b[r]; Ws[(16 + 4 * q + r) * G2_TS + cc] = (bf16)y1b[r]; Ws[(32 + 4 * q + r) * G2_TS + cc] = (bf16)y2b[r]; Ws[(48 + 4 * q + r) * G2_TS + cc] = (bf16)y3b[r]; }
                }
            }
        }
        __syncthreads();
#pragma unroll
        for (int k = 0; k < 2; ++k) { const int ch = tid + 512 * k, i = ch >> 4, c8 = ch & 15; *(v4u*)((palt ? palt + (((row0 + i) * DMODEL + h * HD + 8 * c8) & 0x7ffffffull) : wbuf + (row0 + i) * DMODEL + h * HD + 8 * c8)) = *(const LAS v4u*)(Ws + i * G2_TS + 8 * c8); }
    }
#undef G2_ST
#undef G2_LOAD_RAW
}

constexpr int G3_STS = 136, G3_VTS = 72;
constexpr int G3_ST = 0, G3_VT = 64 * G3_STS * 2, G3_END = G3_VT + 64 * G3_VTS * 2;
__device__ __forceinline__ void gdn_scan_phase(LAS unsigned char* lds, bf16* p, const bf16* wbuf, const bf16* attn, const float* g, int vcu, int G, bf16* oalt = nullptr) {
    int tid_ = threadIdx.x; asm volatile("" : "+v"(tid_));
    const int tid = tid_, lane = tid & 63, wid = __builtin_amdgcn_readfirstlane(tid >> 6), r32 = lane & 31, hi = lane >> 5;
    const int role = wid >> 2, a = (wid >> 1) & 1, bb = wid & 1, r = wid >> 1;
    LAS bf16* ST = (LAS bf16*)(lds + G3_ST); LAS bf16* VT = (LAS bf16*)(lds + G3_VT);
    for (int unit = vcu; unit < BATCH * NHEADS * 2; unit += G) {
        const int bh = unit >> 1, e = unit & 1, b = bh >> 4, h = bh & 15;
        for (int i = tid; i < G3_VT / 4; i += NWAVES * 64) ((LAS unsigned*)lds)[i] = 0u;
        f32x16 Sacc = {};
        __syncthreads();
        const bf16* aBase = role == 0 ? wbuf + (size_t)(32 * a + r32) * DMODEL + h * HD + 8 * hi : p + (size_t)(32 * a + r32) * GDN_MAIN + h * HD + 8 * hi;
        const size_t aPitch = role == 0 ? DMODEL : GDN_MAIN;
        const int dkr = 32 * r + r32;
        const bf16* kBase = p + (size_t)(dkr >> 1) * GDN_MAIN + 2048 + h * HD + (dkr & 1) * 64 + 8 * hi;
        const bf16* uBase = p + (size_t)(32 * bb + r32) * GDN_MAIN + 4096 + h * HD + e * 64 + 32 * a + 4 * hi;
        const bf16* pBase = attn + (size_t)(32 * a + r32) * 64 + 8 * hi;
        bf16* oBase = (oalt ? oalt : p + 4096) + h * HD + e * 64 + 32 * bb + r32; const size_t oPitch = oalt ? DMODEL : GDN_MAIN;
        const LAS bf16* sRd = ST + (32 * bb + r32) * G3_STS + 8 * hi; const LAS bf16* vRd = VT + (32 * bb + r32) * G3_VTS + 8 * hi;
        LAS bf16* vWr = VT + (32 * bb + r32) * G3_VTS + 32 * a + 4 * hi; LAS bf16* sWr = ST + (32 * bb + r32) * G3_STS + 32 * r + 4 * hi;
#define G3_LOAD_A(nn) do { const size_t row0_ = (size_t)b * SEQ + (size_t)(nn) * 64; \
            _Pragma("unroll") for (int s = 0; s < 8; ++s) Af[s] = *(const bf16x8*)(aBase + row0_ * aPitch + 16 * s); } while (0)
#define G3_LOAD_U(nn) do { const size_t row0_ = (size_t)b * SEQ + (size_t)(nn) * 64; \
            _Pragma("unroll") for (int q = 0; q < 4; ++q) Uf[q] = *(const v2u*)(uBase + row0_ * GDN_MAIN + 8 * q); } while (0)
#define G3_LOAD_PK(nn) do { const size_t row0_ = (size_t)b * SEQ + (size_t)(nn) * 64; \
            if (role == 1) { const bf16* pp_ = pBase + ((size_t)(b * 64 + (nn)) * 16 + h) * 4096; _Pragma("unroll") for (int s = 0; s < 4; ++s) Pf[s] = *(const bf16x8*)(pp_ + 16 * s); } \
            _Pragma("unroll") for (int s = 0; s < 4; ++s) Kf[s] = *(const bf16x8*)(kBase + row0_ * GDN_MAIN + 16 * s); \
            dd = __expf(g[(row0_ + 63) * 16 + h]); } while (0)
        bf16x8 Af[8], Kf[4], Pf[4]; v2u Uf[4]; float dd;
#pragma unroll
        for (int s = 0; s < 4; ++s) { Pf[s] = (bf16x8){0, 0, 0, 0, 0, 0, 0, 0}; Uf[s] = (v2u){0u, 0u}; }
        G3_LOAD_A(0); if (role == 0) G3_LOAD_U(0); G3_LOAD_PK(0);
#pragma unroll 1
        for (int n = 0; n < 64; ++n) {
            const size_t row0_ = (size_t)b * SEQ + (size_t)n * 64; const int nn = (n + 1 < 64) ? n + 1 : n;
            f32x16 acc_ = {};
#pragma unroll
            for (int s = 0; s < 8; ++s) acc_ = MFMA32(Af[s], *(const LAS bf16x8*)(sRd + 16 * s), acc_);
            G3_LOAD_A(nn);
            if (role == 0) {
#pragma unroll
                for (int q = 0; q < 4; ++q) { v2u w_;
                    w_.x = pk2(bflo(Uf[q].x) - acc_[4 * q], bfhi(Uf[q].x) - acc_[4 * q + 1]); w_.y = pk2(bflo(Uf[q].y) - acc_[4 * q + 2], bfhi(Uf[q].y) - acc_[4 * q + 3]);
                    *(LAS v2u*)(vWr + 8 * q) = w_; }
                G3_LOAD_U(nn);
            }
            WG_BAR();
            bf16x8 Vf_[4];
#pragma unroll
            for (int s = 0; s < 4; ++s) Vf_[s] = *(const LAS bf16x8*)(vRd + 16 * s);
            if (role == 1) {
#pragma unroll
                for (int s = 0; s < 4; ++s) acc_ = MFMA32(Pf[s], Vf_[s], acc_);
#pragma unroll
                for (int rr = 0; rr < 16; ++rr) oBase[(row0_ + 32 * a + (rr & 3) + 8 * (rr >> 2) + 4 * hi) * oPitch] = (bf16)f2bf(acc_[rr]);
            }
            Sacc = Sacc * dd;
#pragma unroll
            for (int s = 0; s < 4; ++s) Sacc = MFMA32(Kf[s], Vf_[s], Sacc);
            G3_LOAD_PK(nn);
#pragma unroll
            for (int q = 0; q < 4; ++q) { v2u w_; w_.x = pk2(Sacc[4 * q], Sacc[4 * q + 1]); w_.y = pk2(Sacc[4 * q + 2], Sacc[4 * q + 3]); *(LAS v2u*)(sWr + 8 * q) = w_; }
            WG_BAR();
        }
#undef G3_LOAD_A
#undef G3_LOAD_U
#undef G3_LOAD_PK
        VM_WAIT(); __syncthreads();
    }
}

__device__ __forceinline__ void gdn_gate_phase(bf16* p, const float* norm_w, int gw, int NGW, int lane, bf16* oalt = nullptr) {
    for (int m = gw; m < MROWS; m += NGW) {
        bf16* orow = p + (size_t)m * GDN_MAIN + 4096; const bf16* zrow = p + (size_t)m * GDN_MAIN + 6144;
#pragma unroll
        for (int it = 0; it < 4; ++it) { const int col = it * 512 + lane * 8;
            const v4u ov = *(const v4u*)(orow + col), zv = *(const v4u*)(zrow + col);
            float o[8] = {bflo(ov.x), bfhi(ov.x), bflo(ov.y), bfhi(ov.y), bflo(ov.z), bfhi(ov.z), bflo(ov.w), bfhi(ov.w)};
            float z[8] = {bflo(zv.x), bfhi(zv.x), bflo(zv.y), bfhi(zv.y), bflo(zv.z), bfhi(zv.z), bflo(zv.w), bfhi(zv.w)};
            float s = 0.f;
#pragma unroll
            for (int c = 0; c < 8; ++c) s += o[c] * o[c];
            s = sum16(s); const float rs = __builtin_amdgcn_rsqf(s * (1.f / HD) + GDN_EPS);
            const f32x4 wa = *(const f32x4*)(norm_w + (col & 127)), wb = *(const f32x4*)(norm_w + (col & 127) + 4);
#pragma unroll
            for (int c = 0; c < 8; ++c) o[c] = o[c] * rs * (c < 4 ? wa[c] : wb[c - 4]) * silu_f(z[c]);
            v4u w; w.x = pk2(o[0], o[1]); w.y = pk2(o[2], o[3]); w.z = pk2(o[4], o[5]); w.w = pk2(o[6], o[7]); *(v4u*)((oalt ? oalt + (size_t)m * DMODEL : orow) + col) = w; }
    }
}

__device__ __forceinline__ void diff_combine_phase(const bf16* o0, const bf16* o1, bf16* og, const float* lam_params  , const float* subln_w, float lambda_init, int gw, int NGW, int lane) {
    const float e1 = wave_sum(lam_params[lane] * lam_params[64 + lane]), e2 = wave_sum(lam_params[128 + lane] * lam_params[192 + lane]);
    const float lam = __expf(e1) - __expf(e2) + lambda_init, post = 1.f - lambda_init;
    for (int m = gw; m < MROWS; m += NGW) {
#pragma unroll
        for (int it = 0; it < 4; ++it) { const int col = it * 512 + lane * 8; const size_t off = (size_t)m * DMODEL + col;
            const v4u av = *(const v4u*)(o0 + off), bv = *(const v4u*)(o1 + off);
            float d[8] = {bflo(av.x) - lam * bflo(bv.x), bfhi(av.x) - lam * bfhi(bv.x), bflo(av.y) - lam * bflo(bv.y), bfhi(av.y) - lam * bfhi(bv.y),
                          bflo(av.z) - lam * bflo(bv.z), bfhi(av.z) - lam * bfhi(bv.z), bflo(av.w) - lam * bflo(bv.w), bfhi(av.w) - lam * bfhi(bv.w)};
            float s = 0.f;
#pragma unroll
            for (int c = 0; c < 8; ++c) s += d[c] * d[c];
            s = sum16(s); const float rs = post * __builtin_amdgcn_rsqf(s * (1.f / HD) + SUBLN_EPS);
            const f32x4 wa = *(const f32x4*)(subln_w + (col & 127)), wb = *(const f32x4*)(subln_w + (col & 127) + 4);
#pragma unroll
            for (int c = 0; c < 8; ++c) d[c] = d[c] * rs * (c < 4 ? wa[c] : wb[c - 4]);
            v4u w; w.x = pk2(d[0], d[1]); w.y = pk2(d[2], d[3]); w.z = pk2(d[4], d[5]); w.w = pk2(d[6], d[7]); *(v4u*)(og + off) = w; }
    }
}
#ifndef PG8_SP2
#define PG8_SP2 true
#endif
#ifndef PG8_ALIGN
#define PG8_ALIGN true
#endif
#ifndef EN_P0
#define EN_P0 1
#endif
#ifndef EN_G1
#define EN_G1 1
#endif
#ifndef EN_G2
#define EN_G2 1
#endif
#ifndef EN_G3
#define EN_G3 1
#endif
#ifndef EN_G4
#define EN_G4 1
#endif
#ifndef EN_G5
#define EN_G5 1
#endif
#ifndef EN_G6
#define EN_G6 1
#endif
#ifndef EN_G7
#define EN_G7 1
#endif
#ifndef EN_G8
#define EN_G8 1
#endif
#ifndef EN_G9
#define EN_G9 1
#endif
#ifndef EN_D1
#define EN_D1 1
#endif
#ifndef EN_D2
#define EN_D2 1
#endif
#ifndef EN_D3
#define EN_D3 1
#endif
#ifndef EN_D4
#define EN_D4 1
#endif
#ifndef EN_D5
#define EN_D5 1
#endif
#ifndef EN_D6U
#define EN_D6U 1
#endif
#ifndef EN_D6D
#define EN_D6D 1
#endif
#ifndef EN_D7
#define EN_D7 1
#endif
#ifndef REP_P0
#define REP_P0 1
#endif
#ifndef REP_G1
#define REP_G1 1
#endif
#ifndef REP_G2
#define REP_G2 1
#endif
#ifndef REP_G3
#define REP_G3 1
#endif
#ifndef REP_G4
#define REP_G4 1
#endif
#ifndef REP_G5
#define REP_G5 1
#endif
#ifndef REP_G6
#define REP_G6 1
#endif
#ifndef REP_G7
#define REP_G7 1
#endif
#ifndef REP_G8
#define REP_G8 1
#endif
#ifndef REP_G9
#define REP_G9 1
#endif
#ifndef REP_D1
#define REP_D1 1
#endif
#ifndef REP_D2
#define REP_D2 1
#endif
#ifndef REP_D3
#define REP_D3 1
#endif
#ifndef REP_D4
#define REP_D4 1
#endif
#ifndef REP_D5
#define REP_D5 1
#endif
#ifndef REP_D6U
#define REP_D6U 1
#endif
#ifndef REP_D6D
#define REP_D6D 1
#endif
#ifndef REP_D7
#define REP_D7 1
#endif
#ifndef PROBE_NOSTORE
#define PROBE_NOSTORE 0
#endif
struct Args { const float* in[16]; float* out; unsigned char* ws; int ph_lo, ph_hi; };
__global__ void __launch_bounds__(NWAVES * 64, 2) yoco_fwd(Args args) {
    extern __shared__ __attribute__((aligned(16))) unsigned char lds_raw[];
    LAS unsigned char* lds = (LAS unsigned char*)lds_raw;
    volatile LAS unsigned* MISC = (volatile LAS unsigned*)(lds + MISC_OFF);
    const int tid = threadIdx.x, lane = tid & 63, wave = __builtin_amdgcn_readfirstlane(tid >> 6);
    const int G = gridDim.x, bx = blockIdx.x, vcu = (G % 8 == 0) ? (bx % 8) * (G / 8) + bx / 8 : bx;
    const int gw = vcu * NWAVES + wave, NGW = G * NWAVES, gtid = vcu * NWAVES * 64 + tid, NGT = G * NWAVES * 64;
    const float* ln_g = args.in[14]; const float* ln_b = args.in[15];
    for (int u = tid; u < (LDS_BYTES - LDSCTL_OFF) / 4; u += NWAVES * 64) ((LAS unsigned*)(lds + LDSCTL_OFF))[u] = 0u;
    __syncthreads();
    XcdBarrier bar; bar.bar = (unsigned*)(args.ws + WS_CTL) + CW_BAR; bar.x = 0; bar.st = nullptr;
    if (!MK_PER_PHASE) bar = xcd_barrier_post((unsigned*)(args.ws + WS_CTL) + CW_BAR, MISC + 8);
    const int lo = args.ph_lo, hi = args.ph_hi;
#define IN(k) (lo <= (k) && (k) < hi)
#define FRESH_LANE() int ln_ = lane; asm volatile("" : "+v"(ln_)); unsigned char* ws_ = args.ws; asm volatile("" : "+s"(ws_)); int gw_ = gw, vcu_ = vcu, bx_ = bx; asm volatile("" : "+s"(gw_), "+s"(vcu_), "+s"(bx_))
#define x_in         (args.in[0])
#define gdn_w_in     (args.in[1])
#define gdn_conv_w   (args.in[2])
#define gdn_a_log    (args.in[3])
#define gdn_dt_bias  (args.in[4])
#define gdn_norm_w   (args.in[5])
#define gdn_w_out    (args.in[6])
#define diff_w_q     (args.in[7])
#define diff_lambda  (args.in[8])
#define diff_subln_w (args.in[9])
#define diff_w_o     (args.in[10])
#define shared_w_kv  (args.in[11])
#define mlp_w_up     (args.in[12])
#define mlp_w_down   (args.in[13])
#define ones  ((float*)(ws_ + WS_ONES))
#define zeros ((float*)(ws_ + WS_ZEROS))
#define mu    ((float*)(ws_ + WS_MU))
#define rstd  ((float*)(ws_ + WS_RSTD))
#define beta  ((float*)(ws_ + WS_BETA))
#define gdec  ((float*)(ws_ + WS_G))
#define halo  ((bf16*)(ws_ + WS_HALO))
#define WA    ((bf16*)(ws_ + WS_WA))
#define WB    ((bf16*)(ws_ + WS_WB))
#define attnb ((bf16*)(ws_ + WS_ATTN))
#define XB    ((bf16*)(ws_ + WS_XB))
#define Y     ((float*)(ws_ + WS_Y))
#define R1    ((bf16*)(ws_ + WS_R1))
#define Kb    (R1)
#define Vb    (R1 + QTR / 2)
#define Qb    (R1 + 2 * (QTR / 2))
#define O0    (R1 + 3 * (QTR / 2))
#define O1    (XB)
#define HID   (Qb)
#define SEAM(k) do { if (!MK_PER_PHASE && (k) + 1 < hi) xcd_barrier(bar); } while (0)

    for (int rep_ = 0; rep_ < REP_P0; ++rep_) if (EN_P0 && IN(0)) { FRESH_LANE();
        for (int i = gtid; i < DMODEL; i += NGT) { ones[i] = 1.f; zeros[i] = 0.f; }
        for (int i = gtid; i < MROWS; i += NGT) { mu[i] = 0.f; rstd[i] = 1.f; }
        for (int m = gw_; m < MROWS; m += NGW) row_to_bf16(x_in + (size_t)m * DMODEL, XB + (size_t)m * DMODEL, ln_);
        convert_w(lds, gw_, NGW, wave, ln_, gdn_w_in, DMODEL, GDN_PROJ, 0, GDN_PROJ, WA, 0);
        SEAM(0);
    }
    for (int l = 0; l < 2; ++l) {
        const int pb = 1 + 9 * l;
        for (int rep_ = 0; rep_ < REP_G1; ++rep_) if (EN_G1 && IN(pb + 0)) { FRESH_LANE();
            pg8::Gemm g{XB, WA, MROWS, GDN_MAIN, DMODEL, DMODEL}; pg8::StaticOrder S; S.init(MROWS, GDN_MAIN, G, bx_);
            pg8::EpiStore<0> E{R1, GDN_MAIN, 0, 0, -1, 1.f, halo};
            pg8::gemm_phase<pg8::EpiStore<0>, pg8::StaticOrder, PG8_ALIGN, PG8_SP2>(lds + RING_OFF, g, S, E);
            ba_proj(XB, WA, gdn_a_log + l * 16, gdn_dt_bias + l * 16, beta, gdec, gw_, NGW, ln_);
            SEAM(pb + 0);
        }
        for (int rep_ = 0; rep_ < REP_G2; ++rep_) if (EN_G2 && IN(pb + 1)) { FRESH_LANE(); gdn_chunk_phase(lds, R1, halo, beta, gdec, XB, attnb, gdn_conv_w + (size_t)l * 4 * CONVC, vcu_, G, (rep_ + 1 < REP_G2) ? (bf16*)args.out : nullptr); SEAM(pb + 1); }
        for (int rep_ = 0; rep_ < REP_G3; ++rep_) if (EN_G3 && IN(pb + 2)) { FRESH_LANE(); gdn_scan_phase(lds, R1, XB, attnb, gdec, vcu_, G, (rep_ + 1 < REP_G3) ? (bf16*)args.out : nullptr); SEAM(pb + 2); }
        for (int rep_ = 0; rep_ < REP_G4; ++rep_) if (EN_G4 && IN(pb + 3)) { FRESH_LANE();
            gdn_gate_phase(R1, gdn_norm_w + l * HD, gw_, NGW, ln_, (rep_ + 1 < REP_G4) ? (bf16*)args.out : nullptr);
            convert_w(lds, gw_, NGW, wave, ln_, gdn_w_out + (size_t)l * DMODEL * DMODEL, DMODEL, DMODEL, 0, DMODEL, WA, 0);
            convert_w(lds, gw_, NGW, wave, ln_, mlp_w_up + (size_t)l * DMODEL * DFF, DMODEL, DFF, 0, DFF, WB, 0);
            SEAM(pb + 3);
        }
        for (int rep_ = 0; rep_ < REP_G5; ++rep_) if (EN_G5 && IN(pb + 4)) { FRESH_LANE();
            pg8::Gemm g{R1 + 4096, WA, MROWS, DMODEL, DMODEL, GDN_MAIN}; pg8::StaticOrder S; S.init(MROWS, DMODEL, G, bx_);
            const float* yin = (l == 0) ? x_in : Y; const float* xg = (l == 0) ? ones : ln_g + (size_t)((l - 1) * 2 + 1) * DMODEL; const float* xbt = (l == 0) ? zeros : ln_b + (size_t)((l - 1) * 2 + 1) * DMODEL;
            pg8::EpiResid E{yin, (rep_ + 1 < REP_G5) ? args.out : Y, mu, rstd, xg, xbt, DMODEL, ALPHA_RES};
            pg8::gemm_phase<pg8::EpiResid, pg8::StaticOrder, PG8_ALIGN, PG8_SP2>(lds + RING_OFF, g, S, E);
            SEAM(pb + 4);
        }
        const float* g1 = ln_g + (size_t)(l * 2) * DMODEL; const float* b1 = ln_b + (size_t)(l * 2) * DMODEL;
        for (int rep_ = 0; rep_ < REP_G6; ++rep_) if (EN_G6 && IN(pb + 5)) { FRESH_LANE();
            ln_pass(Y, g1, b1, mu, rstd, XB, nullptr, gw_, NGW, ln_);
            convert_w(lds, gw_, NGW, wave, ln_, mlp_w_down + (size_t)l * DFF * DMODEL, DFF, DMODEL, 0, DMODEL, WA, 0);
            SEAM(pb + 5);
        }
        for (int rep_ = 0; rep_ < REP_G7; ++rep_) if (EN_G7 && IN(pb + 6)) { FRESH_LANE();
            pg8::Gemm g{XB, WB, MROWS, DFF, DMODEL, DMODEL}; pg8::StaticOrder S; S.init(MROWS, DFF, G, bx_);
            pg8::EpiStore<1> E{R1, DFF, 0, 0, -1, 1.f, nullptr};
            pg8::gemm_phase<pg8::EpiStore<1>, pg8::StaticOrder, PG8_ALIGN, PG8_SP2>(lds + RING_OFF, g, S, E);
            SEAM(pb + 6);
        }
        for (int rep_ = 0; rep_ < REP_G8; ++rep_) if (EN_G8 && IN(pb + 7)) { FRESH_LANE();
            pg8::Gemm g{R1, WA, MROWS, DMODEL, DFF, DFF}; pg8::StaticOrder S; S.init(MROWS, DMODEL, G, bx_);
            pg8::EpiResid E{Y, (rep_ + 1 < REP_G8) ? args.out : Y, mu, rstd, g1, b1, DMODEL, ALPHA_RES};
            pg8::gemm_phase<pg8::EpiResid, pg8::StaticOrder, PG8_ALIGN, PG8_SP2>(lds + RING_OFF, g, S, E);
            SEAM(pb + 7);
        }
        for (int rep_ = 0; rep_ < REP_G9; ++rep_) if (EN_G9 && IN(pb + 8)) { FRESH_LANE();
            const float* g2 = ln_g + (size_t)(l * 2 + 1) * DMODEL; const float* b2 = ln_b + (size_t)(l * 2 + 1) * DMODEL;
            ln_pass(Y, g2, b2, mu, rstd, XB, nullptr, gw_, NGW, ln_);
            if (l == 0) convert_w(lds, gw_, NGW, wave, ln_, gdn_w_in + (size_t)DMODEL * GDN_PROJ, DMODEL, GDN_PROJ, 0, GDN_PROJ, WA, 0);
            else { convert_w(lds, gw_, NGW, wave, ln_, shared_w_kv, DMODEL, 2 * DMODEL, 0, 2 * DMODEL, WA, 0);
                   convert_w(lds, gw_, NGW, wave, ln_, diff_w_q, DMODEL, DMODEL, 0, DMODEL, WA, 2 * DMODEL); }
            SEAM(pb + 8);
        }
    }
    for (int j = 0; j < 2; ++j) {
        const int pb = 19 + 10 * j, L = 2 + j;
        const float* xg = ln_g + (size_t)((L - 1) * 2 + 1) * DMODEL; const float* xbt = ln_b + (size_t)((L - 1) * 2 + 1) * DMODEL;
        for (int rep_ = 0; rep_ < REP_D1; ++rep_) if (EN_D1 && IN(pb + 0)) { FRESH_LANE();
            const int N = (j == 0) ? 3 * DMODEL : DMODEL;
            pg8::Gemm g{XB, WA, MROWS, N, DMODEL, DMODEL}; pg8::StaticOrder S; S.init(MROWS, N, G, bx_);
            pg8::EpiStore<0> E{(j == 0) ? Kb : Qb, DMODEL, (j == 0) ? DMODEL : 0, QTR / 2, (j == 0) ? 2 : 0, dattn::C2, nullptr};
            pg8::gemm_phase<pg8::EpiStore<0>, pg8::StaticOrder, PG8_ALIGN, PG8_SP2>(lds + RING_OFF, g, S, E);
            SEAM(pb + 0);
        }
        for (int rep_ = 0; rep_ < REP_D2; ++rep_) if (EN_D2 && IN(pb + 1)) { FRESH_LANE();
            const float lambda_init = 0.8f - 0.6f * expf(-0.3f * (float)L);
            const float* lp = diff_lambda + (size_t)j * 256;
            const float e1 = wave_sum(lp[ln_] * lp[64 + ln_]), e2 = wave_sum(lp[128 + ln_] * lp[192 + ln_]);
            const dattn::Params AP{(const dattn::bf16*)Qb, (const dattn::bf16*)Kb, (const dattn::bf16*)Vb, (dattn::bf16*)Qb, diff_subln_w + j * HD, __expf(e1) - __expf(e2) + lambda_init, 1.f - lambda_init};
            dattn::phase<8>((char*)lds_raw + RING_OFF, AP, G, bx_);
            convert_w(lds, gw_, NGW, wave, ln_, diff_w_o + (size_t)j * DMODEL * DMODEL, DMODEL, DMODEL, 0, DMODEL, WB, 0);
            convert_w(lds, gw_, NGW, wave, ln_, mlp_w_up + (size_t)L * DMODEL * DFF, DMODEL, DFF, 0, DFF, WA, 0);
            SEAM(pb + 1);
        }
        for (int rep_ = 0; rep_ < REP_D4; ++rep_) if (EN_D4 && IN(pb + 3)) { FRESH_LANE();
            pg8::Gemm g{Qb, WB, MROWS, DMODEL, DMODEL, DMODEL}; pg8::StaticOrder S; S.init(MROWS, DMODEL, G, bx_);
            pg8::EpiResid E{Y, (rep_ + 1 < REP_D4) ? args.out : Y, mu, rstd, xg, xbt, DMODEL, ALPHA_RES};
            pg8::gemm_phase<pg8::EpiResid, pg8::StaticOrder, PG8_ALIGN, PG8_SP2>(lds + RING_OFF, g, S, E);
            SEAM(pb + 3);
        }
        const float* g1 = ln_g + (size_t)(L * 2) * DMODEL; const float* b1 = ln_b + (size_t)(L * 2) * DMODEL;
        for (int rep_ = 0; rep_ < REP_D5; ++rep_) if (EN_D5 && IN(pb + 4)) { FRESH_LANE();
            ln_pass(Y, g1, b1, mu, rstd, XB, nullptr, gw_, NGW, ln_);
            convert_w(lds, gw_, NGW, wave, ln_, mlp_w_down + (size_t)L * DFF * DMODEL, DFF, DMODEL, 0, DMODEL, WB, 0);
            SEAM(pb + 4);
        }
        for (int hf = 0; hf < 2; ++hf) {
            const size_t roff = (size_t)hf * (MROWS / 2);
            for (int rep_ = 0; rep_ < REP_D6U; ++rep_) if (EN_D6U && IN(pb + 5 + 2 * hf)) { FRESH_LANE();
                pg8::Gemm g{XB + roff * DMODEL, WA, MROWS / 2, DFF, DMODEL, DMODEL}; pg8::StaticOrder S; S.init(MROWS / 2, DFF, G, bx_);
                pg8::EpiStore<1> E{(PROBE_NOSTORE && rep_ + 1 < REP_D6U) ? (bf16*)nullptr : HID, DFF, 0, 0, -1, 1.f, nullptr};
                pg8::gemm_phase<pg8::EpiStore<1>, pg8::StaticOrder, PG8_ALIGN, PG8_SP2>(lds + RING_OFF, g, S, E);
                SEAM(pb + 5 + 2 * hf);
            }
            for (int rep_ = 0; rep_ < REP_D6D; ++rep_) if (EN_D6D && IN(pb + 6 + 2 * hf)) { FRESH_LANE();
                pg8::Gemm g{HID, WB, MROWS / 2, DMODEL, DFF, DFF}; pg8::StaticOrder S; S.init(MROWS / 2, DMODEL, G, bx_);
                pg8::EpiResid E{Y + roff * DMODEL, ((rep_ + 1 < REP_D6D) ? args.out : Y) + roff * DMODEL, mu + roff, rstd + roff, g1, b1, DMODEL, ALPHA_RES};
                pg8::gemm_phase<pg8::EpiResid, pg8::StaticOrder, PG8_ALIGN, PG8_SP2>(lds + RING_OFF, g, S, E);
                SEAM(pb + 6 + 2 * hf);
            }
        }
        for (int rep_ = 0; rep_ < REP_D7; ++rep_) if (EN_D7 && IN(pb + 9)) { FRESH_LANE();
            const float* g2 = ln_g + (size_t)(L * 2 + 1) * DMODEL; const float* b2 = ln_b + (size_t)(L * 2 + 1) * DMODEL;
            if (j == 0) { ln_pass(Y, g2, b2, mu, rstd, XB, nullptr, gw_, NGW, ln_);
                          convert_w(lds, gw_, NGW, wave, ln_, diff_w_q + (size_t)DMODEL * DMODEL, DMODEL, DMODEL, 0, DMODEL, WA, 0); }
            else { ln_pass(Y, g2, b2, mu, rstd, nullptr, args.out, gw_, NGW, ln_); }
            SEAM(pb + 9);
        }
    }
#undef IN
#undef SEAM
}

extern "C" void kernel_launch(void* const* d_in, const int* in_sizes, int n_in, void* d_out, int out_size, void* d_ws, size_t ws_size, hipStream_t stream) {
    static int grid = 0;
    if (grid == 0) {
        if (n_in != 16 || in_sizes[0] != MROWS * DMODEL || out_size != MROWS * DMODEL || ws_size < WS_END) { fprintf(stderr, "kernel_launch: unexpected shapes / workspace (n_in %d, ws %zu < %zu); nothing launched\n", n_in, ws_size, (size_t)WS_END); grid = -1; return; }
        int dev = 0, cus = 0, per_cu = 0;
        if (hipGetDevice(&dev) != hipSuccess || hipDeviceGetAttribute(&cus, hipDeviceAttributeMultiprocessorCount, dev) != hipSuccess) { grid = -1; return; }
        if (hipFuncSetAttribute((const void*)yoco_fwd, hipFuncAttributeMaxDynamicSharedMemorySize, LDS_BYTES) != hipSuccess) { fprintf(stderr, "kernel_launch: hipFuncSetAttribute failed\n"); grid = -1; return; }
        if (hipOccupancyMaxActiveBlocksPerMultiprocessor(&per_cu, (const void*)yoco_fwd, NWAVES * 64, LDS_BYTES) != hipSuccess || per_cu < 1)
            fprintf(stderr, "kernel_launch: note: occupancy query reports %d workgroups per CU\n", per_cu);
        (void)hipGetLastError();
        grid = cus;
    }
    if (grid < 0) return;
    if (hipMemsetAsync((char*)d_ws + WS_CTL, 0, CTL_ZERO_BYTES, stream) != hipSuccess) return;
    Args a{};
    for (int i = 0; i < 16; ++i) a.in[i] = (const float*)d_in[i];
    a.out = (float*)d_out; a.ws = (unsigned char*)d_ws;
#if MK_PER_PHASE
    for (int k = 0; k < N_PHASES; ++k) { a.ph_lo = k; a.ph_hi = k + 1; hipLaunchKernelGGL(yoco_fwd, dim3(grid), dim3(NWAVES * 64), LDS_BYTES, stream, a); }
#else
    a.ph_lo = 0; a.ph_hi = N_PHASES;
    hipLaunchKernelGGL(yoco_fwd, dim3(grid), dim3(NWAVES * 64), LDS_BYTES, stream, a);
#endif
    const hipError_t le = hipPeekAtLastError();
    if (le != hipSuccess) fprintf(stderr, "kernel_launch: launch failed: %s\n", hipGetErrorName(le));
}
```

Baseline: 16.25 ms.

## Keep residual in bf16, store GEMM outputs and fuse residual add into LayerNorm

The fp32 residual-stream epilogue that read the fp32 residual and normalisation stats is removed. Output-projection GEMMs now store a bf16 sublayer output, and a new LayerNorm pass computes alpha*x + h from the bf16 normalised input and that output. This cuts fp32 residual traffic and the separate mean/rstd round trip, at the cost of holding the residual only in bf16, which lowers precision. It also adds sc1 cache-hint stores, explicit global address-space casts, a scan input buffer change, and optional priority and skip macros.

```diff
diff --git a/kernel.hip b/kernel.hip
--- a/kernel.hip
+++ b/kernel.hip
@@ -1,3 +1,4 @@
+#define PG8_STORE_SC1 1
 #include <hip/hip_runtime.h>
 #include <hip/hip_bf16.h>
 #include <cstdio>
@@ -10,6 +11,10 @@
 typedef short bf16x8 __attribute__((ext_vector_type(8)));
 typedef float f32x4 __attribute__((ext_vector_type(4)));
 typedef unsigned u32x4 __attribute__((ext_vector_type(4)));
+#define PG8_GAS __attribute__((address_space(1)))
+#ifndef PG8_STORE_SC1
+#define PG8_STORE_SC1 0
+#endif
 constexpr int BM = 256, BK = 64, HALF = 128, HTB = HALF * BK * 2  , STAGE_BYTES = 8 * HTB, NXCD = 8, WGM = 8;
 
 __host__ __device__ __forceinline__ int lds_byte(int r, int c) { const int st = (r >> 4) * 2 + (c >> 5), rr = r & 15, cc = c & 31, ob = rr * 64 + cc * 2; return st * 1024 + (ob ^ (((ob >> 9) & 1) << 5)); }
@@ -38,45 +43,30 @@
     static constexpr bool PERM = true, AFTER_DRAIN = false;
     bf16_t* O; int ldc; int split_cols; size_t split_stride; int scale_tile; float scale0; bf16_t* halo;
     __device__ __forceinline__ void operator()(const f32x4 (&acc)[2][2][4][2], const Unit& u, int wr, int wc, int fr, int fq) const {
-        const int row0 = u.pm * BM + wr * 64 + fr; int colt = u.pn * BM; bf16_t* base = O;
+        const int row0 = u.pm * BM + wr * 64 + fr; int colt = u.pn * BM; PG8_GAS bf16_t* base = (PG8_GAS bf16_t*)O; PG8_GAS bf16_t* hal = (PG8_GAS bf16_t*)halo;
         int t = 0; if (split_cols) { t = colt / split_cols; base += (size_t)t * split_stride; colt -= t * split_cols; }
         const float sc = (t == scale_tile) ? scale0 : 1.f;
         const int col0 = colt + wc * 32 + 8 * fq;
 #pragma unroll
         for (int ai = 0; ai < 2; ++ai)
 #pragma unroll
-            for (int m = 0; m < 4; ++m) { const int row = row0 + ai * HALF + m * 16; bf16_t* rowp = base + (size_t)row * ldc + col0;
+            for (int m = 0; m < 4; ++m) { const int row = row0 + ai * HALF + m * 16; PG8_GAS bf16_t* rowp = base + (size_t)row * ldc + col0;
 #pragma unroll
                 for (int bj = 0; bj < 2; ++bj) { f32x4 v0 = acc[ai][bj][m][0], v1 = acc[ai][bj][m][1];
                     if (ACT == 1) {
 #pragma unroll
                         for (int e = 0; e < 4; ++e) { const float a = fmaxf(v0[e], 0.f), b = fmaxf(v1[e], 0.f); v0[e] = a * a; v1[e] = b * b; } }
-                    v0 = v0 * sc; v1 = v1 * sc; u32x4 w; w.x = cvt_pk_bf16(v0[0], v0[1]); w.y = cvt_pk_bf16(v0[2], v0[3]); w.z = cvt_pk_bf16(v1[0], v1[1]); w.w = cvt_pk_bf16(v1[2], v1[3]);
-                    if (O != nullptr) *(u32x4*)(rowp + bj * HALF) = w; else asm volatile("" :: "v"(w));
-                    if (halo != nullptr && m == 3 && fr >= 13) { const int c = col0 + bj * HALF; if (c < 6144) *(u32x4*)(halo + ((size_t)(row >> 6) * 3 + (fr - 13)) * 6144 + c) = w; }
+                    if (sc != 1.f) { v0 = v0 * sc; v1 = v1 * sc; }
+                    u32x4 w; w.x = cvt_pk_bf16(v0[0], v0[1]); w.y = cvt_pk_bf16(v0[2], v0[3]); w.z = cvt_pk_bf16(v1[0], v1[1]); w.w = cvt_pk_bf16(v1[2], v1[3]);
+#if PG8_STORE_SC1
+                    if (O != nullptr) asm volatile("global_store_dwordx4 %0, %1, off sc1\n\ts_nop 1" :: "v"(rowp + bj * HALF), "v"(w) : "memory"); else asm volatile("" :: "v"(w));
+#else
+                    if (O != nullptr) *(PG8_GAS u32x4*)(rowp + bj * HALF) = w; else asm volatile("" :: "v"(w));
+#endif
+                    if (halo != nullptr && m == 3 && fr >= 13) { const int c = col0 + bj * HALF; if (c < 6144) *(PG8_GAS u32x4*)(hal + ((size_t)(row >> 6) * 3 + (fr - 13)) * 6144 + c) = w; }
                 } }
     }
 };
-struct EpiResid {
-    static constexpr bool PERM = false, AFTER_DRAIN = false;
-    const float* yin; float* yout; const float* mu; const float* rstd; const float* g; const float* b; int ldc; float alpha;
-    __device__ __forceinline__ void operator()(const f32x4 (&acc)[2][2][4][2], const Unit& u, int wr, int wc, int fr, int fq) const {
-        const int row0 = u.pm * BM + wr * 64 + fr; const int col0 = u.pn * BM + wc * 32 + 4 * fq;
-#pragma unroll
-        for (int ai = 0; ai < 2; ++ai)
-#pragma unroll
-            for (int m = 0; m < 4; ++m) { const int row = row0 + ai * HALF + m * 16; const float mr = mu[row], rs = rstd[row]; const size_t off = (size_t)row * ldc + col0;
-#pragma unroll
-                for (int bj = 0; bj < 2; ++bj)
-#pragma unroll
-                    for (int n = 0; n < 2; ++n) { const f32x4 yv = *(const f32x4*)(yin + off + bj * HALF + n * 16);
-                        const f32x4 gv = *(const f32x4*)(g + col0 + bj * HALF + n * 16), bv = *(const f32x4*)(b + col0 + bj * HALF + n * 16);
-                        const f32x4 xv = ((yv - mr) * rs) * gv + bv;
-                        *(f32x4*)(yout + off + bj * HALF + n * 16) = xv * alpha + acc[ai][bj][m][n]; }
-                if (m & 1) asm volatile("" ::: "memory"); }
-    }
-};
-
 template <class Epi, class Sched, bool ALIGN_EPI = false, bool SP2 = false>
 __device__ __forceinline__ void gemm_phase(PG8_LAS unsigned char* lds, const Gemm g, const Sched& S, const Epi& E) {
     int tid_ = threadIdx.x; asm volatile("" : "+v"(tid_));
@@ -196,6 +186,9 @@
 #undef PG8_SCHED
 }
 }
+#ifndef ATTN_PRIO
+#define ATTN_PRIO 0
+#endif
 namespace dattn {
 using bf16=__hip_bfloat16;
 using bf16x8=__attribute__((ext_vector_type(8)))short;
@@ -271,6 +264,7 @@
   int tid_=threadIdx.x; asm volatile("":"+v"(tid_));
   const int tid=tid_,lane=tid&63,r32=lane&31,hi=lane>>5; const int wid=__builtin_amdgcn_readfirstlane(tid>>6);
   const int cmp=wid&1,rbk=wid>>1;
+  if(ATTN_PRIO&&wid>=4)__builtin_amdgcn_s_setprio(1);
   const long rowbase=(long)b*SEQ; const int q0=qb*QB;
   const bf16*Qw=P.Q+(rowbase+q0+rbk*QBLK)*DM+h*HDV+cmp*64;
   const bf16*Kh=P.K+rowbase*DM+h*HDV,*Vh=P.V+rowbase*DM+h*HDV;
@@ -289,7 +283,7 @@
   DMA_K(0,0);DMA_V(0,0);DMA_K(1,SLOTB);
   bf16x8 qr[4];
   #pragma unroll
-  for(int d0=0;d0<4;++d0)qr[d0]=*reinterpret_cast<const bf16x8*>(&Qw[(long)r32*DM+d0*16+hi*8]);
+  for(int d0=0;d0<4;++d0)qr[d0]=*(const __attribute__((address_space(1))) bf16x8*)(&Qw[(long)r32*DM+d0*16+hi*8]);
   float mhat=0.f,l_reg=0.f;f32x16 o[4];o[0]=f32x16{};o[1]=f32x16{};o[2]=f32x16{};o[3]=f32x16{};const f32x16 zero16=f32x16{};
   const int qrel=rbk*QBLK+r32;
   #define CMASK(P0,P1,t) do{int jb_=(t)-(NT-2); if(jb_>=0)cmask(P0,P1,jb_,qrel,hi);}while(0)
@@ -400,7 +394,8 @@
   asm volatile("s_waitcnt lgkmcnt(0)\n\ts_barrier":::"memory");
   { const bf16*s0=(const bf16*)(shm)+(wid&~1)*4096; const bf16*s1=s0+4096;
     bf16*Ow=P.O+(rowbase+q0+rbk*QBLK)*DM+h*HDV; const int ch=lane&15;
-    const float4 wa=*(const float4*)(P.subln_w+ch*8), wb=*(const float4*)(P.subln_w+ch*8+4);
+    typedef float f32x4_t __attribute__((ext_vector_type(4)));
+    const f32x4_t wa=*(const __attribute__((address_space(1))) f32x4_t*)(P.subln_w+ch*8), wb=*(const __attribute__((address_space(1))) f32x4_t*)(P.subln_w+ch*8+4);
     #pragma unroll
     for(int i=0;i<4;++i){ const int row=16*cmp+4*i+(lane>>4);
       const u32x4 a=*(const u32x4*)(s0+row*128+ch*8), bq=*(const u32x4*)(s1+row*128+ch*8);
@@ -413,9 +408,10 @@
       for(int k=0;k<8;++k)s+=d[k]*d[k];
       s+=__shfl_xor(s,1);s+=__shfl_xor(s,2);s+=__shfl_xor(s,4);s+=__shfl_xor(s,8);
       const float rs=P.post*__builtin_amdgcn_rsqf(s*(1.f/128.f)+1e-5f);
-      u32x4 w; w[0]=cvtpk_s(d[0]*rs*wa.x,d[1]*rs*wa.y); w[1]=cvtpk_s(d[2]*rs*wa.z,d[3]*rs*wa.w); w[2]=cvtpk_s(d[4]*rs*wb.x,d[5]*rs*wb.y); w[3]=cvtpk_s(d[6]*rs*wb.z,d[7]*rs*wb.w);
-      *(u32x4*)(Ow+(long)row*DM+ch*8)=w; } }
+      u32x4 w; w[0]=cvtpk_s(d[0]*rs*wa[0],d[1]*rs*wa[1]); w[1]=cvtpk_s(d[2]*rs*wa[2],d[3]*rs*wa[3]); w[2]=cvtpk_s(d[4]*rs*wb[0],d[5]*rs*wb[1]); w[3]=cvtpk_s(d[6]*rs*wb[2],d[7]*rs*wb[3]);
+      *(__attribute__((address_space(1))) u32x4*)(Ow+(long)row*DM+ch*8)=w; } }
   asm volatile("s_waitcnt lgkmcnt(0)\n\ts_barrier":::"memory");
+  if(ATTN_PRIO&&wid>=4)__builtin_amdgcn_s_setprio(0);
   #undef DMA_K
   #undef DMA_V
   #undef CMASK
@@ -564,7 +560,7 @@
     const int kb = item / nblk, nb = item % nblk, k0 = 64 * kb, n0 = 32 * nb;
     float wv[32];
 #pragma unroll
-    for (int i = 0; i < 32; ++i) wv[i] = W[(size_t)(k0 + 2 * i + (lane >> 5)) * ldw + n_begin + n0 + (lane & 31)];
+    for (int i = 0; i < 32; ++i) wv[i] = ((const GAS float*)W)[(size_t)(k0 + 2 * i + (lane >> 5)) * ldw + n_begin + n0 + (lane & 31)];
 #pragma unroll
     for (int i = 0; i < 32; ++i) scr[(2 * i + (lane >> 5)) * 33 + (lane & 31)] = wv[i];
     LDS_WAIT(); asm volatile("" ::: "memory");
@@ -585,49 +581,40 @@
 #pragma unroll
     for (int j = 0; j < 8; ++j) { const f32x4 v = xr[64 * j]; v2u w; w.x = pk2(v.x, v.y); w.y = pk2(v.z, v.w); o8[64 * j] = w; }
 }
-__device__ __forceinline__ void ln_row(const float* yrow, const float* g, const float* b, float* mu, float* rstd, bf16* xbrow, float* outrow, int lane) {
-    const GAS f32x4* yr = (const GAS f32x4*)yrow + lane;
-    f32x4 v[8]; float s = 0.f;
-#pragma unroll
-    for (int j = 0; j < 8; ++j) { v[j] = yr[64 * j]; s += (v[j].x + v[j].y) + (v[j].z + v[j].w); }
-    const float mean = wave_sum(s) * (1.f / DMODEL); float s2 = 0.f;
-#pragma unroll
-    for (int j = 0; j < 8; ++j) { v[j] = v[j] - mean; s2 += (v[j].x * v[j].x + v[j].y * v[j].y) + (v[j].z * v[j].z + v[j].w * v[j].w); }
-    const float rs = 1.f / sqrtf(wave_sum(s2) * (1.f / DMODEL) + LN_EPS);
-    if (lane == 0) { *mu = mean; *rstd = rs; }
-    const GAS f32x4* gr = (const GAS f32x4*)g + lane; const GAS f32x4* br = (const GAS f32x4*)b + lane;
-#pragma unroll
-    for (int j = 0; j < 8; ++j) { const f32x4 o = (v[j] * rs) * gr[64 * j] + br[64 * j];
-        if (xbrow) { v2u w; w.x = pk2(o.x, o.y); w.y = pk2(o.z, o.w); ((GAS v2u*)xbrow + lane)[64 * j] = w; }
-        if (outrow) ((GAS f32x4*)outrow + lane)[64 * j] = o; }
-}
-
-__device__ __forceinline__ void ln_pass(const float* y, const float* g, const float* b, float* mu, float* rstd, bf16* xb, float* outf, int gw, int NGW, int lane) {
+__device__ __forceinline__ void ln_pass_b(const bf16* xb_in, const bf16* hb, const float* g, const float* b, bf16* xb_out, float* outf, float alpha, int gw, int NGW, int lane) {
+    const GAS f32x4* gr = (const GAS f32x4*)g + 2 * lane; const GAS f32x4* br = (const GAS f32x4*)b + 2 * lane;
     for (int m = gw; m < MROWS; m += 2 * NGW) {
-        const int m1 = m + NGW;
-        if (m1 >= MROWS) { ln_row(y + (size_t)m * DMODEL, g, b, mu + m, rstd + m, xb ? xb + (size_t)m * DMODEL : nullptr, outf ? outf + (size_t)m * DMODEL : nullptr, lane); continue; }
-        const GAS f32x4* y0 = (const GAS f32x4*)(y + (size_t)m * DMODEL) + lane; const GAS f32x4* y1 = (const GAS f32x4*)(y + (size_t)m1 * DMODEL) + lane;
-        f32x4 v0[8], v1[8]; float s0 = 0.f, s1 = 0.f;
-#pragma unroll
-        for (int j = 0; j < 8; ++j) { v0[j] = y0[64 * j]; v1[j] = y1[64 * j]; }
-#pragma unroll
-        for (int j = 0; j < 8; ++j) { s0 += (v0[j].x + v0[j].y) + (v0[j].z + v0[j].w); s1 += (v1[j].x + v1[j].y) + (v1[j].z + v1[j].w); }
+        const int m1 = (m + NGW < MROWS) ? m + NGW : m;
+        const GAS v4u* x0 = (const GAS v4u*)(xb_in + (size_t)m * DMODEL) + lane; const GAS v4u* x1 = (const GAS v4u*)(xb_in + (size_t)m1 * DMODEL) + lane;
+        const GAS v4u* h0 = (const GAS v4u*)(hb + (size_t)m * DMODEL) + lane;   const GAS v4u* h1 = (const GAS v4u*)(hb + (size_t)m1 * DMODEL) + lane;
+        v4u xa[4], xc[4], ha[4], hc[4];
+#pragma unroll
+        for (int j = 0; j < 4; ++j) { xa[j] = x0[64 * j]; xc[j] = x1[64 * j]; ha[j] = h0[64 * j]; hc[j] = h1[64 * j]; }
+        float y0[32], y1[32]; float s0 = 0.f, s1 = 0.f;
+#pragma unroll
+        for (int j = 0; j < 4; ++j)
+#pragma unroll
+            for (int k = 0; k < 4; ++k) { y0[8 * j + 2 * k] = alpha * bflo(xa[j][k]) + bflo(ha[j][k]); y0[8 * j + 2 * k + 1] = alpha * bfhi(xa[j][k]) + bfhi(ha[j][k]);
+                                          y1[8 * j + 2 * k] = alpha * bflo(xc[j][k]) + bflo(hc[j][k]); y1[8 * j + 2 * k + 1] = alpha * bfhi(xc[j][k]) + bfhi(hc[j][k]); }
+#pragma unroll
+        for (int k = 0; k < 32; ++k) { s0 += y0[k]; s1 += y1[k]; }
 #pragma unroll
         for (int o = 1; o < 64; o <<= 1) { s0 += __shfl_xor(s0, o); s1 += __shfl_xor(s1, o); }
         const float mean0 = s0 * (1.f / DMODEL), mean1 = s1 * (1.f / DMODEL); float q0 = 0.f, q1 = 0.f;
 #pragma unroll
-        for (int j = 0; j < 8; ++j) { v0[j] = v0[j] - mean0; v1[j] = v1[j] - mean1;
-            q0 += (v0[j].x * v0[j].x + v0[j].y * v0[j].y) + (v0[j].z * v0[j].z + v0[j].w * v0[j].w); q1 += (v1[j].x * v1[j].x + v1[j].y * v1[j].y) + (v1[j].z * v1[j].z + v1[j].w * v1[j].w); }
+        for (int k = 0; k < 32; ++k) { y0[k] -= mean0; y1[k] -= mean1; q0 += y0[k] * y0[k]; q1 += y1[k] * y1[k]; }
 #pragma unroll
         for (int o = 1; o < 64; o <<= 1) { q0 += __shfl_xor(q0, o); q1 += __shfl_xor(q1, o); }
         const float rs0 = 1.f / sqrtf(q0 * (1.f / DMODEL) + LN_EPS), rs1 = 1.f / sqrtf(q1 * (1.f / DMODEL) + LN_EPS);
-        if (lane == 0) { mu[m] = mean0; rstd[m] = rs0; mu[m1] = mean1; rstd[m1] = rs1; }
-        const GAS f32x4* gr = (const GAS f32x4*)g + lane; const GAS f32x4* br = (const GAS f32x4*)b + lane;
-#pragma unroll
-        for (int j = 0; j < 8; ++j) { const f32x4 gg = gr[64 * j], bb = br[64 * j]; const f32x4 o0 = (v0[j] * rs0) * gg + bb, o1 = (v1[j] * rs1) * gg + bb;
-            if (xb) { v2u w0, w1; w0.x = pk2(o0.x, o0.y); w0.y = pk2(o0.z, o0.w); w1.x = pk2(o1.x, o1.y); w1.y = pk2(o1.z, o1.w);
-                ((GAS v2u*)(xb + (size_t)m * DMODEL) + lane)[64 * j] = w0; ((GAS v2u*)(xb + (size_t)m1 * DMODEL) + lane)[64 * j] = w1; }
-            if (outf) { ((GAS f32x4*)(outf + (size_t)m * DMODEL) + lane)[64 * j] = o0; ((GAS f32x4*)(outf + (size_t)m1 * DMODEL) + lane)[64 * j] = o1; } }
+#pragma unroll
+        for (int j = 0; j < 4; ++j) { const f32x4 ga = gr[128 * j], gb = gr[128 * j + 1], ba = br[128 * j], bb = br[128 * j + 1];
+            float o0[8], o1[8];
+#pragma unroll
+            for (int k = 0; k < 8; ++k) { const float gg = k < 4 ? ga[k] : gb[k - 4], bv = k < 4 ? ba[k] : bb[k - 4]; o0[k] = y0[8 * j + k] * rs0 * gg + bv; o1[k] = y1[8 * j + k] * rs1 * gg + bv; }
+            if (xb_out) { v4u w0, w1; w0.x = pk2(o0[0], o0[1]); w0.y = pk2(o0[2], o0[3]); w0.z = pk2(o0[4], o0[5]); w0.w = pk2(o0[6], o0[7]); w1.x = pk2(o1[0], o1[1]); w1.y = pk2(o1[2], o1[3]); w1.z = pk2(o1[4], o1[5]); w1.w = pk2(o1[6], o1[7]);
+                ((GAS v4u*)(xb_out + (size_t)m * DMODEL) + lane)[64 * j] = w0; ((GAS v4u*)(xb_out + (size_t)m1 * DMODEL) + lane)[64 * j] = w1; }
+            if (outf) { GAS f32x4* p0 = (GAS f32x4*)(outf + (size_t)m * DMODEL) + 2 * lane + 128 * j; GAS f32x4* p1 = (GAS f32x4*)(outf + (size_t)m1 * DMODEL) + 2 * lane + 128 * j;
+                p0[0] = (f32x4){o0[0], o0[1], o0[2], o0[3]}; p0[1] = (f32x4){o0[4], o0[5], o0[6], o0[7]}; p1[0] = (f32x4){o1[0], o1[1], o1[2], o1[3]}; p1[1] = (f32x4){o1[4], o1[5], o1[6], o1[7]}; } }
     }
 }
 #define MFMA32(a, b, c) __builtin_amdgcn_mfma_f32_32x32x16_bf16((a), (b), (c), 0, 0, 0)
@@ -635,49 +622,54 @@
 __device__ __forceinline__ void ba_proj(const bf16* xb, const bf16* wt  , const float* a_log, const float* dt_bias, float* beta, float* g, int gw, int NGW, int lane) {
     const int r32 = lane & 31, hi = lane >> 5;
     for (int wu = gw; wu < MROWS / 32; wu += NGW) {
-        const bf16* ap = xb + (size_t)(wu * 32 + r32) * DMODEL + 8 * hi; const bf16* bp = wt + (size_t)(GDN_MAIN + r32) * DMODEL + 8 * hi;
+        const GAS bf16* ap = (const GAS bf16*)xb + (size_t)(wu * 32 + r32) * DMODEL + 8 * hi; const GAS bf16* bp = (const GAS bf16*)wt + (size_t)(GDN_MAIN + r32) * DMODEL + 8 * hi;
         f32x16 acc = {};
 #pragma unroll 1
         for (int s0 = 0; s0 < DMODEL / 16; s0 += 8) {
             bf16x8 a[8], b[8];
 #pragma unroll
-            for (int s = 0; s < 8; ++s) { a[s] = *(const bf16x8*)(ap + (s0 + s) * 16); b[s] = *(const bf16x8*)(bp + (s0 + s) * 16); }
+            for (int s = 0; s < 8; ++s) { a[s] = *(const GAS bf16x8*)(ap + (s0 + s) * 16); b[s] = *(const GAS bf16x8*)(bp + (s0 + s) * 16); }
 #pragma unroll
             for (int s = 0; s < 8; ++s) acc = MFMA32(a[s], b[s], acc);
         }
-        const int j = r32 & 15; const float al = -__expf(a_log[j]), db = dt_bias[j];
+        const int j = r32 & 15; const float al = -__expf(((const GAS float*)a_log)[j]), db = ((const GAS float*)dt_bias)[j]; GAS float* betag = (GAS float*)beta; GAS float* gg_ = (GAS float*)g;
 #pragma unroll
         for (int r = 0; r < 16; ++r) { const int t = wu * 32 + (r & 3) + 8 * (r >> 2) + 4 * hi; const float v = acc[r];
-            if (r32 < 16) beta[(size_t)t * 16 + j] = __builtin_amdgcn_rcpf(1.f + __expf(-v));
-            else { const float z = v + db; const float sp = z > 20.f ? z : log1pf(__expf(z)); g[(size_t)t * 16 + j] = al * sp; } }
-    }
-}
-
+            if (r32 < 16) betag[(size_t)t * 16 + j] = __builtin_amdgcn_rcpf(1.f + __expf(-v));
+            else { const float z = v + db; const float sp = z > 20.f ? z : log1pf(__expf(z)); gg_[(size_t)t * 16 + j] = al * sp; } }
+    }
+}
+
+#ifndef G2_SKIP
+#define G2_SKIP 0
+#endif
 #ifndef PROBE_G2_NOSCAT
 #define PROBE_G2_NOSCAT 0
 #endif
 typedef short bf16x4 __attribute__((ext_vector_type(4)));
 #define MFMA16K16(a, b, c) __builtin_amdgcn_mfma_f32_16x16x16bf16_1k((a), (b), (c), 0, 0, 0)
 constexpr int G2_TS = 136;
-constexpr int G2_AS = 68, G2_ANS = 72;
+constexpr int G2_AS = 68, G2_ANS = 72, G2_US = 68;
 constexpr int G2_A = 0, G2_GC = G2_A + 64 * G2_AS * 4, G2_BT = G2_GC + 256, G2_AN = G2_BT + 256, G2_TB = G2_AN + 64 * G2_ANS * 2, G2_Q = G2_TB + 2048, G2_K = G2_Q + 64 * G2_TS * 2, G2_V = G2_K + 64 * G2_TS * 2,
               G2_W = G2_V + 64 * G2_TS * 2, G2_END = G2_W + 64 * G2_TS * 2;
 static_assert(G2_END <= RING_BYTES, "G2 LDS");
 __device__ __forceinline__ bf16x4 pack4(f32x4 v) { v2u w; w.x = pk2(v[0], v[1]); w.y = pk2(v[2], v[3]); return __builtin_bit_cast(bf16x4, w); }
-__device__ __forceinline__ void gdn_chunk_phase(LAS unsigned char* lds, bf16* p, const bf16* halo, const float* beta, float* g, bf16* wbuf, bf16* attn, const float* conv_w, int vcu, int G, bf16* palt = nullptr) {
+__device__ __forceinline__ void gdn_chunk_phase(LAS unsigned char* lds, bf16* p_, const bf16* halo_, const float* beta_, float* g_, bf16* wbuf_, bf16* attn_, const float* conv_w_, int vcu, int G, bf16* palt_ = nullptr) {
 #define G2_ST(off) ((palt ? palt + ((size_t)(off) & 0x7ffffffull) : p + (size_t)(off)))
     int tid_ = threadIdx.x; asm volatile("" : "+v"(tid_));
     const int tid0 = tid_, lane0 = tid0 & 63, wid0 = __builtin_amdgcn_readfirstlane(tid0 >> 6);
+    GAS bf16* const p = (GAS bf16*)p_; const GAS bf16* const halo = (const GAS bf16*)halo_; const GAS float* const beta = (const GAS float*)beta_; GAS float* const g = (GAS float*)g_;
+    GAS bf16* const wbuf = (GAS bf16*)wbuf_; GAS bf16* const attn = (GAS bf16*)attn_; const GAS float* const conv_w = (const GAS float*)conv_w_; GAS bf16* const palt = (GAS bf16*)palt_;
     LAS bf16* Qs = (LAS bf16*)(lds + G2_Q); LAS bf16* Ks = (LAS bf16*)(lds + G2_K); LAS bf16* Vs = (LAS bf16*)(lds + G2_V); LAS bf16* Ws = (LAS bf16*)(lds + G2_W);
     LAS float* As = (LAS float*)(lds + G2_A); LAS float* gcs = (LAS float*)(lds + G2_GC); LAS float* bts = (LAS float*)(lds + G2_BT);
-    LAS bf16* An = (LAS bf16*)(lds + G2_AN); LAS bf16* Tb = (LAS bf16*)(lds + G2_TB);
-    asm volatile("" : "+v"(Qs), "+v"(Ks), "+v"(Vs), "+v"(Ws), "+v"(As), "+v"(gcs), "+v"(bts), "+v"(An), "+v"(Tb));
+    LAS bf16* An = (LAS bf16*)(lds + G2_AN); LAS bf16* Tb = (LAS bf16*)(lds + G2_TB); LAS bf16* Us = (LAS bf16*)(lds + G2_A);
+    asm volatile("" : "+v"(Qs), "+v"(Ks), "+v"(Vs), "+v"(Ws), "+v"(As), "+v"(gcs), "+v"(bts), "+v"(An), "+v"(Tb), "+v"(Us));
     v4u rawv[3][5]; float gpre = 0.f, bpre = 0.f;
 #define G2_LOAD_RAW(uu, LN, WD) do { const int cg_ = (uu) >> 4, h_ = (uu) & 15, n_ = cg_ & 63; const size_t r0_ = (size_t)cg_ * 64; const int cgp_l = (LN) & 15, tA_l = 8 * (WD) + 2 * ((LN) >> 4); \
         _Pragma("unroll") for (int X = 0; X < 3; ++X) { const int col_ = X * 2048 + h_ * HD + 8 * cgp_l; \
             _Pragma("unroll") for (int rr = 0; rr < 5; ++rr) { const int rel = tA_l - 3 + rr; v4u v = {0u, 0u, 0u, 0u}; \
-                if (rel >= 0) v = *(const v4u*)(p + (r0_ + rel) * GDN_MAIN + col_); \
-                else if (n_ > 0) v = *(const v4u*)(halo + ((size_t)(cg_ - 1) * 3 + (rel + 3)) * CONVC + col_); \
+                if (rel >= 0) v = *(const GAS v4u*)(p + (r0_ + rel) * GDN_MAIN + col_); \
+                else if (n_ > 0) v = *(const GAS v4u*)(halo + ((size_t)(cg_ - 1) * 3 + (rel + 3)) * CONVC + col_); \
                 rawv[X][rr] = v; } } \
         if ((WD) == 0) { gpre = g[(r0_ + (LN)) * 16 + h_]; bpre = beta[(r0_ + (LN)) * 16 + h_]; } } while (0)
     if (vcu < NCG * NHEADS) G2_LOAD_RAW(vcu, lane0, wid0);
@@ -699,7 +691,7 @@
 #pragma unroll
                 for (int c = 0; c < 8; ++c) { o0[c] = 0.f; o1[c] = 0.f; }
 #pragma unroll
-                for (int j = 0; j < 4; ++j) { const f32x4 wa = *(const f32x4*)(conv_w + (size_t)j * CONVC + col), wb = *(const f32x4*)(conv_w + (size_t)j * CONVC + col + 4);
+                for (int j = 0; j < 4; ++j) { const f32x4 wa = *(const GAS f32x4*)(conv_w + (size_t)j * CONVC + col), wb = *(const GAS f32x4*)(conv_w + (size_t)j * CONVC + col + 4);
 #pragma unroll
                     for (int c = 0; c < 8; ++c) { const float w = c < 4 ? wa[c] : wb[c - 4]; o0[c] += w * raw[j][c]; o1[c] += w * raw[j + 1][c]; } }
                 float s0 = 0.f, s1 = 0.f;
@@ -723,7 +715,7 @@
         }
         __syncthreads();
         if (u + G < NCG * NHEADS) G2_LOAD_RAW(u + G, lane, wid);
-        {
+        if (!((G2_SKIP & 4) && palt)) {
             const int rb = (wid >> 1) & 1, cb = wid & 1; const bool isA = wid < 4;
             f32x16 acc = {};
             if (!(rb == 0 && cb == 1)) {
@@ -732,14 +724,13 @@
                 for (int s = 0; s < 8; ++s) acc = MFMA32(*(const LAS bf16x8*)(Ar + 16 * s), *(const LAS bf16x8*)(Br + 16 * s), acc);
             }
             const int j = 32 * cb + r32; const float gj = gcs[j];
-            bf16* at = palt ? palt + (((size_t)u * 4096 + 0x4000000ull) & 0x7ffffffull) : attn + (size_t)u * 4096;
 #pragma unroll
             for (int r = 0; r < 16; ++r) { const int i = 32 * rb + (r & 3) + 8 * (r >> 2) + 4 * hi; const float gi = gcs[i];
                 if (isA) { const float d = (i > j) ? __expf(gi - gj) : 0.f; const float a = (i > j) ? bts[i] * acc[r] * d : 0.f; As[i * G2_AS + j] = a; An[i * G2_ANS + j] = (bf16)f2bf(-a); }
-                else { const float d = (i >= j) ? __expf(gi - gj) : 0.f; const bf16 av = (bf16)f2bf((i >= j) ? acc[r] * d : 0.f); if (!(PROBE_G2_NOSCAT && palt)) at[i * 64 + j] = av; else asm volatile("" :: "v"(av)); } }
+                else { const float d = (i >= j) ? __expf(gi - gj) : 0.f; Ws[i * G2_TS + j] = (bf16)f2bf((i >= j) ? acc[r] * d : 0.f); } }
         }
         __syncthreads();
-        if (wid == 0) {
+        if (wid == 0 && !((G2_SKIP & 2) && palt)) {
             const int b = lane >> 4, c = lane & 15; float t[16];
             const LAS float* Ab = As + (16 * b) * G2_AS + 16 * b;
 #pragma unroll
@@ -755,22 +746,25 @@
             for (int i = 0; i < 16; ++i) Tb[b * 256 + i * 16 + c] = (bf16)f2bf(t[i]);
         } else if (wid < 5) {
             const int tt = tid - 64, cgp = tt & 15, r0 = tt >> 4;
+            { GAS bf16* at = palt ? palt + (((size_t)u * 4096 + 0x4000000ull) & 0x7ffffffull) : attn + (size_t)u * 4096;
+#pragma unroll
+              for (int k = 0; k < 2; ++k) { const int pc = tt + 256 * k, i = pc >> 3, c8 = pc & 7; *(GAS v4u*)(at + i * 64 + 8 * c8) = *(const LAS v4u*)(Ws + i * G2_TS + 8 * c8); } }
 #pragma unroll
             for (int r = 0; r < 4; ++r) { const int i = r0 + 16 * r; const float e = __expf(gcs[i]); const v4u v = *(const LAS v4u*)(Qs + i * G2_TS + 8 * cgp); v4u w;
                 w.x = pk2(bflo(v.x) * e, bfhi(v.x) * e); w.y = pk2(bflo(v.y) * e, bfhi(v.y) * e); w.z = pk2(bflo(v.z) * e, bfhi(v.z) * e); w.w = pk2(bflo(v.w) * e, bfhi(v.w) * e);
-                *(v4u*)G2_ST((row0 + i) * GDN_MAIN + h * HD + 8 * cgp) = w; }
+                *(GAS v4u*)G2_ST((row0 + i) * GDN_MAIN + h * HD + 8 * cgp) = w; }
         } else {
             const float gl = gcs[63];
             for (int task = tid - 320; task < 256; task += 192) { const int dk = task & 127, th = task >> 7;
-                bf16* dst = G2_ST((row0 + (dk >> 1)) * GDN_MAIN + 2048 + h * HD + (dk & 1) * 64 + 32 * th);
+                GAS bf16* dst = G2_ST((row0 + (dk >> 1)) * GDN_MAIN + 2048 + h * HD + (dk & 1) * 64 + 32 * th);
 #pragma unroll
                 for (int q = 0; q < 4; ++q) { float v[8];
 #pragma unroll
                     for (int k = 0; k < 8; ++k) { const int tk = 32 * th + 8 * q + k; v[k] = bf2f(Ks[tk * G2_TS + dk]) * __expf(gl - gcs[tk]); }
-                    v4u w; w.x = pk2(v[0], v[1]); w.y = pk2(v[2], v[3]); w.z = pk2(v[4], v[5]); w.w = pk2(v[6], v[7]); if (!(PROBE_G2_NOSCAT && palt)) *(v4u*)(dst + 8 * q) = w; else asm volatile("" :: "v"(w)); } }
+                    v4u w; w.x = pk2(v[0], v[1]); w.y = pk2(v[2], v[3]); w.z = pk2(v[4], v[5]); w.w = pk2(v[6], v[7]); if (!(PROBE_G2_NOSCAT && palt)) *(GAS v4u*)(dst + 8 * q) = w; else asm volatile("" :: "v"(w)); } }
         }
         __syncthreads();
-        {
+        if (!((G2_SKIP & 1) && palt)) {
             const int nl = lane & 15, q = lane >> 4; const bool isK = wid >= 4;
             float rsc[16];
 #pragma unroll
@@ -801,8 +795,8 @@
                 f32x4 c3 = MFMA16K16(Aq[3], y0b, R[3]); c3 = MFMA16K16(Aq[4], y1b, c3); c3 = MFMA16K16(Aq[5], y2b, c3);
                 const f32x4 y3 = MFMA16K16(Tq[3], pack4(c3), z4); const bf16x4 y3b = pack4(y3);
                 if (!isK) {
-                    bf16* dst = G2_ST((row0 + (cc & 63)) * GDN_MAIN + 4096 + h * HD + (cc >> 6) * 64 + 4 * q);
-                    if (!(PROBE_G2_NOSCAT && palt)) { *(bf16x4*)(dst) = y0b; *(bf16x4*)(dst + 16) = y1b; *(bf16x4*)(dst + 32) = y2b; *(bf16x4*)(dst + 48) = y3b; } else asm volatile("" :: "v"(y0b), "v"(y1b), "v"(y2b), "v"(y3b));
+                    LAS bf16* dst = Us + cc * G2_US + 4 * q;
+                    *(LAS bf16x4*)(dst) = y0b; *(LAS bf16x4*)(dst + 16) = y1b; *(LAS bf16x4*)(dst + 32) = y2b; *(LAS bf16x4*)(dst + 48) = y3b;
                 } else {
 #pragma unroll
                     for (int r = 0; r < 4; ++r) { Ws[(4 * q + r) * G2_TS + cc] = (bf16)y0b[r]; Ws[(16 + 4 * q + r) * G2_TS + cc] = (bf16)y1b[r]; Ws[(32 + 4 * q + r) * G2_TS + cc] = (bf16)y2b[r]; Ws[(48 + 4 * q + r) * G2_TS + cc] = (bf16)y3b[r]; }
@@ -811,58 +805,70 @@
         }
         __syncthreads();
 #pragma unroll
-        for (int k = 0; k < 2; ++k) { const int ch = tid + 512 * k, i = ch >> 4, c8 = ch & 15; *(v4u*)((palt ? palt + (((row0 + i) * DMODEL + h * HD + 8 * c8) & 0x7ffffffull) : wbuf + (row0 + i) * DMODEL + h * HD + 8 * c8)) = *(const LAS v4u*)(Ws + i * G2_TS + 8 * c8); }
+        for (int k = 0; k < 2; ++k) { const int pc = tid + 512 * k, dv = pc >> 3, c8 = pc & 7;
+            const v2u lo = *(const LAS v2u*)(Us + dv * G2_US + 8 * c8), hi2 = *(const LAS v2u*)(Us + dv * G2_US + 8 * c8 + 4);
+            *(GAS v4u*)G2_ST((row0 + (dv & 63)) * GDN_MAIN + 4096 + h * HD + (dv >> 6) * 64 + 8 * c8) = (v4u){lo.x, lo.y, hi2.x, hi2.y}; }
+#pragma unroll
+        for (int k = 0; k < 2; ++k) { const int ch = tid + 512 * k, i = ch >> 4, c8 = ch & 15; *(GAS v4u*)((palt ? palt + (((row0 + i) * DMODEL + h * HD + 8 * c8) & 0x7ffffffull) : wbuf + (row0 + i) * DMODEL + h * HD + 8 * c8)) = *(const LAS v4u*)(Ws + i * G2_TS + 8 * c8); }
     }
 #undef G2_ST
 #undef G2_LOAD_RAW
 }
 
 constexpr int G3_STS = 136, G3_VTS = 72;
-constexpr int G3_ST = 0, G3_VT = 64 * G3_STS * 2, G3_END = G3_VT + 64 * G3_VTS * 2;
-__device__ __forceinline__ void gdn_scan_phase(LAS unsigned char* lds, bf16* p, const bf16* wbuf, const bf16* attn, const float* g, int vcu, int G, bf16* oalt = nullptr) {
+constexpr int G3_ST = 0, G3_VT = G3_ST + 64 * G3_STS * 2, G3_OT = G3_VT + 64 * G3_VTS * 2, G3_WT = G3_OT + 64 * G3_VTS * 2, G3_QT = G3_WT + 64 * G3_STS * 2, G3_KT = G3_QT + 64 * G3_STS * 2,
+              G3_PT = G3_KT + 128 * G3_VTS * 2, G3_UT = G3_PT + 64 * G3_VTS * 2, G3_END = G3_UT + 64 * G3_VTS * 2;
+static_assert(G3_END <= RING_BYTES, "G3 LDS");
+__device__ __forceinline__ void gdn_scan_phase(LAS unsigned char* lds, bf16* p_, const bf16* wbuf_, const bf16* attn_, const float* g_, int vcu, int G, bf16* oalt_ = nullptr) {
+    GAS bf16* const p = (GAS bf16*)p_; const GAS bf16* const wbuf = (const GAS bf16*)wbuf_; const GAS bf16* const attn = (const GAS bf16*)attn_; const GAS float* const g = (const GAS float*)g_; GAS bf16* const oalt = (GAS bf16*)oalt_;
     int tid_ = threadIdx.x; asm volatile("" : "+v"(tid_));
     const int tid = tid_, lane = tid & 63, wid = __builtin_amdgcn_readfirstlane(tid >> 6), r32 = lane & 31, hi = lane >> 5;
     const int role = wid >> 2, a = (wid >> 1) & 1, bb = wid & 1, r = wid >> 1;
-    LAS bf16* ST = (LAS bf16*)(lds + G3_ST); LAS bf16* VT = (LAS bf16*)(lds + G3_VT);
+    LAS bf16* ST = (LAS bf16*)(lds + G3_ST); LAS bf16* VT = (LAS bf16*)(lds + G3_VT); LAS bf16* OT = (LAS bf16*)(lds + G3_OT);
+    LAS bf16* WT = (LAS bf16*)(lds + G3_WT); LAS bf16* QT = (LAS bf16*)(lds + G3_QT); LAS bf16* KT = (LAS bf16*)(lds + G3_KT); LAS bf16* PT = (LAS bf16*)(lds + G3_PT); LAS bf16* UT = (LAS bf16*)(lds + G3_UT);
     for (int unit = vcu; unit < BATCH * NHEADS * 2; unit += G) {
         const int bh = unit >> 1, e = unit & 1, b = bh >> 4, h = bh & 15;
         for (int i = tid; i < G3_VT / 4; i += NWAVES * 64) ((LAS unsigned*)lds)[i] = 0u;
         f32x16 Sacc = {};
+        const int r16a = tid >> 4, c16 = tid & 15, r8 = tid >> 3, c8 = tid & 7;
+        const GAS bf16* gW = wbuf + (size_t)r16a * DMODEL + h * HD + 8 * c16;
+        const GAS bf16* gQ = p + (size_t)r16a * GDN_MAIN + h * HD + 8 * c16;
+        const GAS bf16* gK = p + (size_t)r16a * GDN_MAIN + 2048 + h * HD + 8 * c16;
+        const GAS bf16* gP = attn + (size_t)r8 * 64 + 8 * c8;
+        const GAS bf16* gU = p + (size_t)r8 * GDN_MAIN + 4096 + h * HD + e * 64 + 8 * c8;
+        LAS bf16* sW = WT + r16a * G3_STS + 8 * c16; LAS bf16* sQ = QT + r16a * G3_STS + 8 * c16;
+        LAS bf16* sK = KT + (2 * r16a + (c16 >> 3)) * G3_VTS + 8 * (c16 & 7);
+        LAS bf16* sP = PT + r8 * G3_VTS + 8 * c8; LAS bf16* sU = UT + r8 * G3_VTS + 8 * c8;
+        GAS bf16* oRow = (oalt ? oalt : p + 4096) + h * HD + e * 64; const size_t oPitch = oalt ? DMODEL : GDN_MAIN;
+        const LAS bf16* aRd = (role == 0 ? WT : QT) + (32 * a + r32) * G3_STS + 8 * hi;
+        const LAS bf16* sRd = ST + (32 * bb + r32) * G3_STS + 8 * hi; const LAS bf16* vRd = VT + (32 * bb + r32) * G3_VTS + 8 * hi;
+        const LAS bf16* uRd = UT + (32 * bb + r32) * G3_VTS + 32 * a + 4 * hi; const LAS bf16* pRd = PT + (32 * a + r32) * G3_VTS + 8 * hi; const LAS bf16* kRd = KT + (32 * r + r32) * G3_VTS + 8 * hi;
+        LAS bf16* vWr = VT + (32 * bb + r32) * G3_VTS + 32 * a + 4 * hi; LAS bf16* sWr = ST + (32 * bb + r32) * G3_STS + 32 * r + 4 * hi;
+        v4u gw0, gw1, gq0, gq1, gk0, gk1, gp0, gu0; float dd;
+#define G3_LOAD(nn) do { const size_t row0_ = (size_t)b * SEQ + (size_t)(nn) * 64; \
+            gw0 = *(const GAS v4u*)(gW + row0_ * DMODEL); gw1 = *(const GAS v4u*)(gW + (row0_ + 32) * DMODEL); \
+            gq0 = *(const GAS v4u*)(gQ + row0_ * GDN_MAIN); gq1 = *(const GAS v4u*)(gQ + (row0_ + 32) * GDN_MAIN); \
+            gk0 = *(const GAS v4u*)(gK + row0_ * GDN_MAIN); gk1 = *(const GAS v4u*)(gK + (row0_ + 32) * GDN_MAIN); \
+            gp0 = *(const GAS v4u*)(gP + ((size_t)(b * 64 + (nn)) * 16 + h) * 4096); gu0 = *(const GAS v4u*)(gU + row0_ * GDN_MAIN); \
+            dd = __expf(g[(row0_ + 63) * 16 + h]); } while (0)
+        G3_LOAD(0);
         __syncthreads();
-        const bf16* aBase = role == 0 ? wbuf + (size_t)(32 * a + r32) * DMODEL + h * HD + 8 * hi : p + (size_t)(32 * a + r32) * GDN_MAIN + h * HD + 8 * hi;
-        const size_t aPitch = role == 0 ? DMODEL : GDN_MAIN;
-        const int dkr = 32 * r + r32;
-        const bf16* kBase = p + (size_t)(dkr >> 1) * GDN_MAIN + 2048 + h * HD + (dkr & 1) * 64 + 8 * hi;
-        const bf16* uBase = p + (size_t)(32 * bb + r32) * GDN_MAIN + 4096 + h * HD + e * 64 + 32 * a + 4 * hi;
-        const bf16* pBase = attn + (size_t)(32 * a + r32) * 64 + 8 * hi;
-        bf16* oBase = (oalt ? oalt : p + 4096) + h * HD + e * 64 + 32 * bb + r32; const size_t oPitch = oalt ? DMODEL : GDN_MAIN;
-        const LAS bf16* sRd = ST + (32 * bb + r32) * G3_STS + 8 * hi; const LAS bf16* vRd = VT + (32 * bb + r32) * G3_VTS + 8 * hi;
-        LAS bf16* vWr = VT + (32 * bb + r32) * G3_VTS + 32 * a + 4 * hi; LAS bf16* sWr = ST + (32 * bb + r32) * G3_STS + 32 * r + 4 * hi;
-#define G3_LOAD_A(nn) do { const size_t row0_ = (size_t)b * SEQ + (size_t)(nn) * 64; \
-            _Pragma("unroll") for (int s = 0; s < 8; ++s) Af[s] = *(const bf16x8*)(aBase + row0_ * aPitch + 16 * s); } while (0)
-#define G3_LOAD_U(nn) do { const size_t row0_ = (size_t)b * SEQ + (size_t)(nn) * 64; \
-            _Pragma("unroll") for (int q = 0; q < 4; ++q) Uf[q] = *(const v2u*)(uBase + row0_ * GDN_MAIN + 8 * q); } while (0)
-#define G3_LOAD_PK(nn) do { const size_t row0_ = (size_t)b * SEQ + (size_t)(nn) * 64; \
-            if (role == 1) { const bf16* pp_ = pBase + ((size_t)(b * 64 + (nn)) * 16 + h) * 4096; _Pragma("unroll") for (int s = 0; s < 4; ++s) Pf[s] = *(const bf16x8*)(pp_ + 16 * s); } \
-            _Pragma("unroll") for (int s = 0; s < 4; ++s) Kf[s] = *(const bf16x8*)(kBase + row0_ * GDN_MAIN + 16 * s); \
-            dd = __expf(g[(row0_ + 63) * 16 + h]); } while (0)
-        bf16x8 Af[8], Kf[4], Pf[4]; v2u Uf[4]; float dd;
-#pragma unroll
-        for (int s = 0; s < 4; ++s) { Pf[s] = (bf16x8){0, 0, 0, 0, 0, 0, 0, 0}; Uf[s] = (v2u){0u, 0u}; }
-        G3_LOAD_A(0); if (role == 0) G3_LOAD_U(0); G3_LOAD_PK(0);
 #pragma unroll 1
         for (int n = 0; n < 64; ++n) {
             const size_t row0_ = (size_t)b * SEQ + (size_t)n * 64; const int nn = (n + 1 < 64) ? n + 1 : n;
+            *(LAS v4u*)(sW) = gw0; *(LAS v4u*)(sW + 32 * G3_STS) = gw1; *(LAS v4u*)(sQ) = gq0; *(LAS v4u*)(sQ + 32 * G3_STS) = gq1;
+            *(LAS v4u*)(sK) = gk0; *(LAS v4u*)(sK + 64 * G3_VTS) = gk1; *(LAS v4u*)(sP) = gp0; *(LAS v4u*)(sU) = gu0;
+            const float dcur = dd;
+            WG_BAR();
+            G3_LOAD(nn);
             f32x16 acc_ = {};
 #pragma unroll
-            for (int s = 0; s < 8; ++s) acc_ = MFMA32(Af[s], *(const LAS bf16x8*)(sRd + 16 * s), acc_);
-            G3_LOAD_A(nn);
+            for (int s = 0; s < 8; ++s) acc_ = MFMA32(*(const LAS bf16x8*)(aRd + 16 * s), *(const LAS bf16x8*)(sRd + 16 * s), acc_);
             if (role == 0) {
 #pragma unroll
-                for (int q = 0; q < 4; ++q) { v2u w_;
-                    w_.x = pk2(bflo(Uf[q].x) - acc_[4 * q], bfhi(Uf[q].x) - acc_[4 * q + 1]); w_.y = pk2(bflo(Uf[q].y) - acc_[4 * q + 2], bfhi(Uf[q].y) - acc_[4 * q + 3]);
+                for (int q = 0; q < 4; ++q) { const v2u uu = *(const LAS v2u*)(uRd + 8 * q); v2u w_;
+                    w_.x = pk2(bflo(uu.x) - acc_[4 * q], bfhi(uu.x) - acc_[4 * q + 1]); w_.y = pk2(bflo(uu.y) - acc_[4 * q + 2], bfhi(uu.y) - acc_[4 * q + 3]);
                     *(LAS v2u*)(vWr + 8 * q) = w_; }
-                G3_LOAD_U(nn);
             }
             WG_BAR();
             bf16x8 Vf_[4];
@@ -870,63 +876,42 @@
             for (int s = 0; s < 4; ++s) Vf_[s] = *(const LAS bf16x8*)(vRd + 16 * s);
             if (role == 1) {
 #pragma unroll
-                for (int s = 0; s < 4; ++s) acc_ = MFMA32(Pf[s], Vf_[s], acc_);
-#pragma unroll
-                for (int rr = 0; rr < 16; ++rr) oBase[(row0_ + 32 * a + (rr & 3) + 8 * (rr >> 2) + 4 * hi) * oPitch] = (bf16)f2bf(acc_[rr]);
+                for (int s = 0; s < 4; ++s) acc_ = MFMA32(*(const LAS bf16x8*)(pRd + 16 * s), Vf_[s], acc_);
+#pragma unroll
+                for (int rr = 0; rr < 16; ++rr) OT[(32 * a + (rr & 3) + 8 * (rr >> 2) + 4 * hi) * G3_VTS + 32 * bb + r32] = (bf16)f2bf(acc_[rr]);
             }
-            Sacc = Sacc * dd;
-#pragma unroll
-            for (int s = 0; s < 4; ++s) Sacc = MFMA32(Kf[s], Vf_[s], Sacc);
-            G3_LOAD_PK(nn);
+            Sacc = Sacc * dcur;
+#pragma unroll
+            for (int s = 0; s < 4; ++s) Sacc = MFMA32(*(const LAS bf16x8*)(kRd + 16 * s), Vf_[s], Sacc);
 #pragma unroll
             for (int q = 0; q < 4; ++q) { v2u w_; w_.x = pk2(Sacc[4 * q], Sacc[4 * q + 1]); w_.y = pk2(Sacc[4 * q + 2], Sacc[4 * q + 3]); *(LAS v2u*)(sWr + 8 * q) = w_; }
             WG_BAR();
-        }
-#undef G3_LOAD_A
-#undef G3_LOAD_U
-#undef G3_LOAD_PK
+            *(GAS v4u*)(oRow + (row0_ + r8) * oPitch + 8 * c8) = *(const LAS v4u*)(OT + r8 * G3_VTS + 8 * c8);
+        }
+#undef G3_LOAD
         VM_WAIT(); __syncthreads();
     }
 }
 
 __device__ __forceinline__ void gdn_gate_phase(bf16* p, const float* norm_w, int gw, int NGW, int lane, bf16* oalt = nullptr) {
     for (int m = gw; m < MROWS; m += NGW) {
-        bf16* orow = p + (size_t)m * GDN_MAIN + 4096; const bf16* zrow = p + (size_t)m * GDN_MAIN + 6144;
+        GAS bf16* orow = (GAS bf16*)p + (size_t)m * GDN_MAIN + 4096; const GAS bf16* zrow = (const GAS bf16*)p + (size_t)m * GDN_MAIN + 6144;
 #pragma unroll
         for (int it = 0; it < 4; ++it) { const int col = it * 512 + lane * 8;
-            const v4u ov = *(const v4u*)(orow + col), zv = *(const v4u*)(zrow + col);
+            const v4u ov = *(const GAS v4u*)(orow + col), zv = *(const GAS v4u*)(zrow + col);
             float o[8] = {bflo(ov.x), bfhi(ov.x), bflo(ov.y), bfhi(ov.y), bflo(ov.z), bfhi(ov.z), bflo(ov.w), bfhi(ov.w)};
             float z[8] = {bflo(zv.x), bfhi(zv.x), bflo(zv.y), bfhi(zv.y), bflo(zv.z), bfhi(zv.z), bflo(zv.w), bfhi(zv.w)};
             float s = 0.f;
 #pragma unroll
             for (int c = 0; c < 8; ++c) s += o[c] * o[c];
             s = sum16(s); const float rs = __builtin_amdgcn_rsqf(s * (1.f / HD) + GDN_EPS);
-            const f32x4 wa = *(const f32x4*)(norm_w + (col & 127)), wb = *(const f32x4*)(norm_w + (col & 127) + 4);
+            const f32x4 wa = *(const GAS f32x4*)((const GAS float*)norm_w + (col & 127)), wb = *(const GAS f32x4*)((const GAS float*)norm_w + (col & 127) + 4);
 #pragma unroll
             for (int c = 0; c < 8; ++c) o[c] = o[c] * rs * (c < 4 ? wa[c] : wb[c - 4]) * silu_f(z[c]);
-            v4u w; w.x = pk2(o[0], o[1]); w.y = pk2(o[2], o[3]); w.z = pk2(o[4], o[5]); w.w = pk2(o[6], o[7]); *(v4u*)((oalt ? oalt + (size_t)m * DMODEL : orow) + col) = w; }
-    }
-}
-
-__device__ __forceinline__ void diff_combine_phase(const bf16* o0, const bf16* o1, bf16* og, const float* lam_params  , const float* subln_w, float lambda_init, int gw, int NGW, int lane) {
-    const float e1 = wave_sum(lam_params[lane] * lam_params[64 + lane]), e2 = wave_sum(lam_params[128 + lane] * lam_params[192 + lane]);
-    const float lam = __expf(e1) - __expf(e2) + lambda_init, post = 1.f - lambda_init;
-    for (int m = gw; m < MROWS; m += NGW) {
-#pragma unroll
-        for (int it = 0; it < 4; ++it) { const int col = it * 512 + lane * 8; const size_t off = (size_t)m * DMODEL + col;
-            const v4u av = *(const v4u*)(o0 + off), bv = *(const v4u*)(o1 + off);
-            float d[8] = {bflo(av.x) - lam * bflo(bv.x), bfhi(av.x) - lam * bfhi(bv.x), bflo(av.y) - lam * bflo(bv.y), bfhi(av.y) - lam * bfhi(bv.y),
-                          bflo(av.z) - lam * bflo(bv.z), bfhi(av.z) - lam * bfhi(bv.z), bflo(av.w) - lam * bflo(bv.w), bfhi(av.w) - lam * bfhi(bv.w)};
-            float s = 0.f;
-#pragma unroll
-            for (int c = 0; c < 8; ++c) s += d[c] * d[c];
-            s = sum16(s); const float rs = post * __builtin_amdgcn_rsqf(s * (1.f / HD) + SUBLN_EPS);
-            const f32x4 wa = *(const f32x4*)(subln_w + (col & 127)), wb = *(const f32x4*)(subln_w + (col & 127) + 4);
-#pragma unroll
-            for (int c = 0; c < 8; ++c) d[c] = d[c] * rs * (c < 4 ? wa[c] : wb[c - 4]);
-            v4u w; w.x = pk2(d[0], d[1]); w.y = pk2(d[2], d[3]); w.z = pk2(d[4], d[5]); w.w = pk2(d[6], d[7]); *(v4u*)(og + off) = w; }
-    }
-}
+            v4u w; w.x = pk2(o[0], o[1]); w.y = pk2(o[2], o[3]); w.z = pk2(o[4], o[5]); w.w = pk2(o[6], o[7]); *(GAS v4u*)((oalt ? (GAS bf16*)oalt + (size_t)m * DMODEL : orow) + col) = w; }
+    }
+}
+
 #ifndef PG8_SP2
 #define PG8_SP2 true
 #endif
@@ -1040,6 +1025,9 @@
 #endif
 #ifndef REP_D7
 #define REP_D7 1
+#endif
+#ifndef REP_BA
+#define REP_BA 1
 #endif
 #ifndef PROBE_NOSTORE
 #define PROBE_NOSTORE 0
@@ -1074,10 +1062,6 @@
 #define shared_w_kv  (args.in[11])
 #define mlp_w_up     (args.in[12])
 #define mlp_w_down   (args.in[13])
-#define ones  ((float*)(ws_ + WS_ONES))
-#define zeros ((float*)(ws_ + WS_ZEROS))
-#define mu    ((float*)(ws_ + WS_MU))
-#define rstd  ((float*)(ws_ + WS_RSTD))
 #define beta  ((float*)(ws_ + WS_BETA))
 #define gdec  ((float*)(ws_ + WS_G))
 #define halo  ((bf16*)(ws_ + WS_HALO))
@@ -1085,19 +1069,16 @@
 #define WB    ((bf16*)(ws_ + WS_WB))
 #define attnb ((bf16*)(ws_ + WS_ATTN))
 #define XB    ((bf16*)(ws_ + WS_XB))
-#define Y     ((float*)(ws_ + WS_Y))
+#define HB    ((bf16*)(ws_ + WS_Y))
+#define WBUF  ((bf16*)(ws_ + WS_Y + QTR))
 #define R1    ((bf16*)(ws_ + WS_R1))
 #define Kb    (R1)
 #define Vb    (R1 + QTR / 2)
 #define Qb    (R1 + 2 * (QTR / 2))
-#define O0    (R1 + 3 * (QTR / 2))
-#define O1    (XB)
 #define HID   (Qb)
 #define SEAM(k) do { if (!MK_PER_PHASE && (k) + 1 < hi) xcd_barrier(bar); } while (0)
 
     for (int rep_ = 0; rep_ < REP_P0; ++rep_) if (EN_P0 && IN(0)) { FRESH_LANE();
-        for (int i = gtid; i < DMODEL; i += NGT) { ones[i] = 1.f; zeros[i] = 0.f; }
-        for (int i = gtid; i < MROWS; i += NGT) { mu[i] = 0.f; rstd[i] = 1.f; }
         for (int m = gw_; m < MROWS; m += NGW) row_to_bf16(x_in + (size_t)m * DMODEL, XB + (size_t)m * DMODEL, ln_);
         convert_w(lds, gw_, NGW, wave, ln_, gdn_w_in, DMODEL, GDN_PROJ, 0, GDN_PROJ, WA, 0);
         SEAM(0);
@@ -1108,11 +1089,12 @@
             pg8::Gemm g{XB, WA, MROWS, GDN_MAIN, DMODEL, DMODEL}; pg8::StaticOrder S; S.init(MROWS, GDN_MAIN, G, bx_);
             pg8::EpiStore<0> E{R1, GDN_MAIN, 0, 0, -1, 1.f, halo};
             pg8::gemm_phase<pg8::EpiStore<0>, pg8::StaticOrder, PG8_ALIGN, PG8_SP2>(lds + RING_OFF, g, S, E);
-            ba_proj(XB, WA, gdn_a_log + l * 16, gdn_dt_bias + l * 16, beta, gdec, gw_, NGW, ln_);
+            { int ln2_ = lane; asm volatile("" : "+v"(ln2_));
+              for (int rb_ = 0; rb_ < REP_BA; ++rb_) ba_proj(XB, WA, gdn_a_log + l * 16, gdn_dt_bias + l * 16, beta, gdec, gw_, NGW, ln2_); }
             SEAM(pb + 0);
         }
-        for (int rep_ = 0; rep_ < REP_G2; ++rep_) if (EN_G2 && IN(pb + 1)) { FRESH_LANE(); gdn_chunk_phase(lds, R1, halo, beta, gdec, XB, attnb, gdn_conv_w + (size_t)l * 4 * CONVC, vcu_, G, (rep_ + 1 < REP_G2) ? (bf16*)args.out : nullptr); SEAM(pb + 1); }
-        for (int rep_ = 0; rep_ < REP_G3; ++rep_) if (EN_G3 && IN(pb + 2)) { FRESH_LANE(); gdn_scan_phase(lds, R1, XB, attnb, gdec, vcu_, G, (rep_ + 1 < REP_G3) ? (bf16*)args.out : nullptr); SEAM(pb + 2); }
+        for (int rep_ = 0; rep_ < REP_G2; ++rep_) if (EN_G2 && IN(pb + 1)) { FRESH_LANE(); gdn_chunk_phase(lds, R1, halo, beta, gdec, WBUF, attnb, gdn_conv_w + (size_t)l * 4 * CONVC, vcu_, G, (rep_ + 1 < REP_G2) ? (bf16*)args.out : nullptr); SEAM(pb + 1); }
+        for (int rep_ = 0; rep_ < REP_G3; ++rep_) if (EN_G3 && IN(pb + 2)) { FRESH_LANE(); gdn_scan_phase(lds, R1, WBUF, attnb, gdec, vcu_, G, (rep_ + 1 < REP_G3) ? (bf16*)args.out : nullptr); SEAM(pb + 2); }
         for (int rep_ = 0; rep_ < REP_G4; ++rep_) if (EN_G4 && IN(pb + 3)) { FRESH_LANE();
             gdn_gate_phase(R1, gdn_norm_w + l * HD, gw_, NGW, ln_, (rep_ + 1 < REP_G4) ? (bf16*)args.out : nullptr);
             convert_w(lds, gw_, NGW, wave, ln_, gdn_w_out + (size_t)l * DMODEL * DMODEL, DMODEL, DMODEL, 0, DMODEL, WA, 0);
@@ -1121,14 +1103,13 @@
         }
         for (int rep_ = 0; rep_ < REP_G5; ++rep_) if (EN_G5 && IN(pb + 4)) { FRESH_LANE();
             pg8::Gemm g{R1 + 4096, WA, MROWS, DMODEL, DMODEL, GDN_MAIN}; pg8::StaticOrder S; S.init(MROWS, DMODEL, G, bx_);
-            const float* yin = (l == 0) ? x_in : Y; const float* xg = (l == 0) ? ones : ln_g + (size_t)((l - 1) * 2 + 1) * DMODEL; const float* xbt = (l == 0) ? zeros : ln_b + (size_t)((l - 1) * 2 + 1) * DMODEL;
-            pg8::EpiResid E{yin, (rep_ + 1 < REP_G5) ? args.out : Y, mu, rstd, xg, xbt, DMODEL, ALPHA_RES};
-            pg8::gemm_phase<pg8::EpiResid, pg8::StaticOrder, PG8_ALIGN, PG8_SP2>(lds + RING_OFF, g, S, E);
+            pg8::EpiStore<0> E{(rep_ + 1 < REP_G5) ? (bf16*)args.out : HB, DMODEL, 0, 0, -1, 1.f, nullptr};
+            pg8::gemm_phase<pg8::EpiStore<0>, pg8::StaticOrder, PG8_ALIGN, PG8_SP2>(lds + RING_OFF, g, S, E);
             SEAM(pb + 4);
         }
         const float* g1 = ln_g + (size_t)(l * 2) * DMODEL; const float* b1 = ln_b + (size_t)(l * 2) * DMODEL;
         for (int rep_ = 0; rep_ < REP_G6; ++rep_) if (EN_G6 && IN(pb + 5)) { FRESH_LANE();
-            ln_pass(Y, g1, b1, mu, rstd, XB, nullptr, gw_, NGW, ln_);
+            ln_pass_b(XB, HB, g1, b1, XB, nullptr, ALPHA_RES, gw_, NGW, ln_);
             convert_w(lds, gw_, NGW, wave, ln_, mlp_w_down + (size_t)l * DFF * DMODEL, DFF, DMODEL, 0, DMODEL, WA, 0);
             SEAM(pb + 5);
         }
@@ -1140,13 +1121,13 @@
         }
         for (int rep_ = 0; rep_ < REP_G8; ++rep_) if (EN_G8 && IN(pb + 7)) { FRESH_LANE();
             pg8::Gemm g{R1, WA, MROWS, DMODEL, DFF, DFF}; pg8::StaticOrder S; S.init(MROWS, DMODEL, G, bx_);
-            pg8::EpiResid E{Y, (rep_ + 1 < REP_G8) ? args.out : Y, mu, rstd, g1, b1, DMODEL, ALPHA_RES};
-            pg8::gemm_phase<pg8::EpiResid, pg8::StaticOrder, PG8_ALIGN, PG8_SP2>(lds + RING_OFF, g, S, E);
+            pg8::EpiStore<0> E{(rep_ + 1 < REP_G8) ? (bf16*)args.out : HB, DMODEL, 0, 0, -1, 1.f, nullptr};
+            pg8::gemm_phase<pg8::EpiStore<0>, pg8::StaticOrder, PG8_ALIGN, PG8_SP2>(lds + RING_OFF, g, S, E);
             SEAM(pb + 7);
         }
         for (int rep_ = 0; rep_ < REP_G9; ++rep_) if (EN_G9 && IN(pb + 8)) { FRESH_LANE();
             const float* g2 = ln_g + (size_t)(l * 2 + 1) * DMODEL; const float* b2 = ln_b + (size_t)(l * 2 + 1) * DMODEL;
-            ln_pass(Y, g2, b2, mu, rstd, XB, nullptr, gw_, NGW, ln_);
+            ln_pass_b(XB, HB, g2, b2, XB, nullptr, ALPHA_RES, gw_, NGW, ln_);
             if (l == 0) convert_w(lds, gw_, NGW, wave, ln_, gdn_w_in + (size_t)DMODEL * GDN_PROJ, DMODEL, GDN_PROJ, 0, GDN_PROJ, WA, 0);
             else { convert_w(lds, gw_, NGW, wave, ln_, shared_w_kv, DMODEL, 2 * DMODEL, 0, 2 * DMODEL, WA, 0);
                    convert_w(lds, gw_, NGW, wave, ln_, diff_w_q, DMODEL, DMODEL, 0, DMODEL, WA, 2 * DMODEL); }
@@ -1155,7 +1136,6 @@
     }
     for (int j = 0; j < 2; ++j) {
         const int pb = 19 + 10 * j, L = 2 + j;
-        const float* xg = ln_g + (size_t)((L - 1) * 2 + 1) * DMODEL; const float* xbt = ln_b + (size_t)((L - 1) * 2 + 1) * DMODEL;
         for (int rep_ = 0; rep_ < REP_D1; ++rep_) if (EN_D1 && IN(pb + 0)) { FRESH_LANE();
             const int N = (j == 0) ? 3 * DMODEL : DMODEL;
             pg8::Gemm g{XB, WA, MROWS, N, DMODEL, DMODEL}; pg8::StaticOrder S; S.init(MROWS, N, G, bx_);
@@ -1167,21 +1147,22 @@
             const float lambda_init = 0.8f - 0.6f * expf(-0.3f * (float)L);
             const float* lp = diff_lambda + (size_t)j * 256;
             const float e1 = wave_sum(lp[ln_] * lp[64 + ln_]), e2 = wave_sum(lp[128 + ln_] * lp[192 + ln_]);
-            const dattn::Params AP{(const dattn::bf16*)Qb, (const dattn::bf16*)Kb, (const dattn::bf16*)Vb, (dattn::bf16*)Qb, diff_subln_w + j * HD, __expf(e1) - __expf(e2) + lambda_init, 1.f - lambda_init};
+            const dattn::Params AP{(const dattn::bf16*)Qb, (const dattn::bf16*)Kb, (const dattn::bf16*)Vb, (rep_ + 1 < REP_D2) ? (dattn::bf16*)args.out : (dattn::bf16*)Qb, diff_subln_w + j * HD, __expf(e1) - __expf(e2) + lambda_init, 1.f - lambda_init};
             dattn::phase<8>((char*)lds_raw + RING_OFF, AP, G, bx_);
-            convert_w(lds, gw_, NGW, wave, ln_, diff_w_o + (size_t)j * DMODEL * DMODEL, DMODEL, DMODEL, 0, DMODEL, WB, 0);
-            convert_w(lds, gw_, NGW, wave, ln_, mlp_w_up + (size_t)L * DMODEL * DFF, DMODEL, DFF, 0, DFF, WA, 0);
+            { int ln2_ = lane; asm volatile("" : "+v"(ln2_));
+              convert_w(lds, gw_, NGW, wave, ln2_, diff_w_o + (size_t)j * DMODEL * DMODEL, DMODEL, DMODEL, 0, DMODEL, WB, 0);
+              convert_w(lds, gw_, NGW, wave, ln2_, mlp_w_up + (size_t)L * DMODEL * DFF, DMODEL, DFF, 0, DFF, WA, 0); }
             SEAM(pb + 1);
         }
         for (int rep_ = 0; rep_ < REP_D4; ++rep_) if (EN_D4 && IN(pb + 3)) { FRESH_LANE();
             pg8::Gemm g{Qb, WB, MROWS, DMODEL, DMODEL, DMODEL}; pg8::StaticOrder S; S.init(MROWS, DMODEL, G, bx_);
-            pg8::EpiResid E{Y, (rep_ + 1 < REP_D4) ? args.out : Y, mu, rstd, xg, xbt, DMODEL, ALPHA_RES};
-            pg8::gemm_phase<pg8::EpiResid, pg8::StaticOrder, PG8_ALIGN, PG8_SP2>(lds + RING_OFF, g, S, E);
+            pg8::EpiStore<0> E{(rep_ + 1 < REP_D4) ? (bf16*)args.out : HB, DMODEL, 0, 0, -1, 1.f, nullptr};
+            pg8::gemm_phase<pg8::EpiStore<0>, pg8::StaticOrder, PG8_ALIGN, PG8_SP2>(lds + RING_OFF, g, S, E);
             SEAM(pb + 3);
         }
         const float* g1 = ln_g + (size_t)(L * 2) * DMODEL; const float* b1 = ln_b + (size_t)(L * 2) * DMODEL;
         for (int rep_ = 0; rep_ < REP_D5; ++rep_) if (EN_D5 && IN(pb + 4)) { FRESH_LANE();
-            ln_pass(Y, g1, b1, mu, rstd, XB, nullptr, gw_, NGW, ln_);
+            ln_pass_b(XB, HB, g1, b1, XB, nullptr, ALPHA_RES, gw_, NGW, ln_);
             convert_w(lds, gw_, NGW, wave, ln_, mlp_w_down + (size_t)L * DFF * DMODEL, DFF, DMODEL, 0, DMODEL, WB, 0);
             SEAM(pb + 4);
         }
@@ -1195,16 +1176,16 @@
             }
             for (int rep_ = 0; rep_ < REP_D6D; ++rep_) if (EN_D6D && IN(pb + 6 + 2 * hf)) { FRESH_LANE();
                 pg8::Gemm g{HID, WB, MROWS / 2, DMODEL, DFF, DFF}; pg8::StaticOrder S; S.init(MROWS / 2, DMODEL, G, bx_);
-                pg8::EpiResid E{Y + roff * DMODEL, ((rep_ + 1 < REP_D6D) ? args.out : Y) + roff * DMODEL, mu + roff, rstd + roff, g1, b1, DMODEL, ALPHA_RES};
-                pg8::gemm_phase<pg8::EpiResid, pg8::StaticOrder, PG8_ALIGN, PG8_SP2>(lds + RING_OFF, g, S, E);
+                pg8::EpiStore<0> E{((rep_ + 1 < REP_D6D) ? (bf16*)args.out : HB) + roff * DMODEL, DMODEL, 0, 0, -1, 1.f, nullptr};
+                pg8::gemm_phase<pg8::EpiStore<0>, pg8::StaticOrder, PG8_ALIGN, PG8_SP2>(lds + RING_OFF, g, S, E);
                 SEAM(pb + 6 + 2 * hf);
             }
         }
         for (int rep_ = 0; rep_ < REP_D7; ++rep_) if (EN_D7 && IN(pb + 9)) { FRESH_LANE();
             const float* g2 = ln_g + (size_t)(L * 2 + 1) * DMODEL; const float* b2 = ln_b + (size_t)(L * 2 + 1) * DMODEL;
-            if (j == 0) { ln_pass(Y, g2, b2, mu, rstd, XB, nullptr, gw_, NGW, ln_);
+            if (j == 0) { ln_pass_b(XB, HB, g2, b2, XB, nullptr, ALPHA_RES, gw_, NGW, ln_);
                           convert_w(lds, gw_, NGW, wave, ln_, diff_w_q + (size_t)DMODEL * DMODEL, DMODEL, DMODEL, 0, DMODEL, WA, 0); }
-            else { ln_pass(Y, g2, b2, mu, rstd, nullptr, args.out, gw_, NGW, ln_); }
+            else { ln_pass_b(XB, HB, g2, b2, nullptr, args.out, ALPHA_RES, gw_, NGW, ln_); }
             SEAM(pb + 9);
         }
     }
```

Measured after the change: 15.16 ms. -6.7%, faster.
